# Kernel optimization log

Measured on AMD Instinct MI355X. Metric: run time of the kernel, lower is better.

Reference implementation:

```python
"""One inference step (DEPTH layers) of a hybrid causal decoder: parallel head groups
(Conformer convolution group + RWKV-7 time-mix group) sharing one combined input projection
and one output projection, then cross-attention into 256 memory tokens, then a gated
ConvFFN; every sub-layer is sandwich RMS-normalised.

Inputs
  x_prompt      (BATCH, SEQ, D_MODEL)          new sequences, positions 0..SEQ-1
  x_sample      (DEC_BATCH, DEC_SEQ, D_MODEL)  new tokens at positions PAST_LEN..PAST_LEN+DEC_SEQ-1
  cache_mem_k   (DEPTH, DEC_BATCH, N_MEM, XA_HEADS, XA_HEAD_DIM)  memory keys (contiguous)
  cache_mem_v   (DEPTH, DEC_BATCH, N_MEM, XA_HEADS, XA_HEAD_DIM)  memory values (contiguous)
  state_conv    (DEPTH, DEC_BATCH, CONV_WIDTH-1, C_CONV)          last 30 GLU outputs (conv group)
  state_shift   (DEPTH, DEC_BATCH, N_RWKV_COLS)                   previous token's projected RWKV columns
  state_wkv     (DEPTH, DEC_BATCH, RWKV_HEADS, RWKV_HEAD_DIM, RWKV_HEAD_DIM)  RWKV-7 matrix state [value, key]
  state_ffn     (DEPTH, DEC_BATCH, FFN_CONV_WIDTH-1, 2*D_FF)      last 2 up-projected FFN rows
  mem_prompt    (BATCH, N_MEM, D_MODEL)        memory tokens of the prompt requests
  then per-layer weights with a leading DEPTH axis.

Output tuple
  (y_prompt (BATCH,SEQ,D_MODEL), y_sample (DEC_BATCH,DEC_SEQ,D_MODEL),
   new_conv_prompt (DEPTH,BATCH,CONV_WIDTH-1,C_CONV), new_conv_sample (DEPTH,DEC_BATCH,CONV_WIDTH-1,C_CONV),
   new_shift_prompt (DEPTH,BATCH,N_RWKV_COLS), new_shift_sample (DEPTH,DEC_BATCH,N_RWKV_COLS),
   new_wkv_prompt (DEPTH,BATCH,H,N,N), new_wkv_sample (DEPTH,DEC_BATCH,H,N,N),
   new_ffn_prompt (DEPTH,BATCH,FFN_CONV_WIDTH-1,2*D_FF), new_ffn_sample (DEPTH,DEC_BATCH,FFN_CONV_WIDTH-1,2*D_FF),
   new_mem_k_prompt (DEPTH,BATCH,N_MEM,XA_HEADS,XA_HEAD_DIM), new_mem_v_prompt (same))
"""
import jax, jax.numpy as jnp
from jax import lax

D_MODEL = 2048
BATCH = 4
SEQ = 2048
DEPTH = 1
DEC_BATCH = 128
DEC_SEQ = 8

MIX_WIDTH = D_MODEL
C_CONV = MIX_WIDTH // 2
CONV_WIDTH = 31
RWKV_HEAD_DIM = 64
RWKV_WIDTH = MIX_WIDTH - C_CONV
RWKV_HEADS = RWKV_WIDTH // RWKV_HEAD_DIM
DECAY_LORA = 96
A_LORA = 96
GATE_LORA = 256
N_RWKV_COLS = 3 * RWKV_WIDTH + DECAY_LORA + A_LORA + GATE_LORA
N_IN_COLS = 2 * C_CONV + N_RWKV_COLS
N_MEM = 256
XA_HEADS = 4
XA_HEAD_DIM = D_MODEL // XA_HEADS
D_FF = 11 * D_MODEL // 4
FFN_CONV_WIDTH = 3
RMS_EPS = 1e-6
LN_EPS = 1e-5
GN_EPS = 64e-5


def rms_norm(x, g):
    xf = x.astype(jnp.float32)
    y = xf * lax.rsqrt(jnp.mean(xf * xf, axis=-1, keepdims=True) + RMS_EPS)
    return (y * g.astype(jnp.float32)).astype(x.dtype)


def layer_norm(x, g, b):
    xf = x.astype(jnp.float32)
    mu = jnp.mean(xf, axis=-1, keepdims=True)
    var = jnp.mean(jnp.square(xf - mu), axis=-1, keepdims=True)
    y = (xf - mu) * lax.rsqrt(var + LN_EPS) * g.astype(jnp.float32) + b.astype(jnp.float32)
    return y.astype(x.dtype)


def causal_dwconv(u, past, w, bias):
    k = w.shape[0]
    t = u.shape[1]
    full = jnp.concatenate([past.astype(u.dtype), u], axis=1)
    wf = w.astype(jnp.float32)
    acc = bias.astype(jnp.float32)
    for j in range(k):
        acc = acc + full[:, j:j + t].astype(jnp.float32) * wf[j]
    return acc.astype(u.dtype), full[:, t:]


def wkv_step(S, inp):
    r, w, k, v, a, b = inp
    sa = jnp.einsum('bhij,bhj->bhi', S, a)
    S = S * w[:, :, None, :] + sa[..., None] * b[:, :, None, :] + v[..., None] * k[:, :, None, :]
    y = jnp.einsum('bhij,bhj->bhi', S, r)
    return S, y


def rwkv7_mix(xs, wkv, p):
    f32 = jnp.float32
    b_, t_ = xs.shape[:2]
    W = RWKV_WIDTH
    heads = lambda z: z.reshape(b_, t_, RWKV_HEADS, RWKV_HEAD_DIM)
    r = xs[..., :W].astype(f32)
    k = xs[..., W:2 * W].astype(f32)
    v = xs[..., 2 * W:3 * W].astype(f32)
    o = 3 * W
    wd = xs[..., o:o + DECAY_LORA]
    ad = xs[..., o + DECAY_LORA:o + DECAY_LORA + A_LORA]
    gd = xs[..., o + DECAY_LORA + A_LORA:]
    w_log = -jax.nn.softplus(-(p['w0'] + jnp.tanh(wd) @ p['w_lora']).astype(f32)) - 0.5
    decay = jnp.exp(-jnp.exp(w_log))
    a = jax.nn.sigmoid((p['a0'] + ad @ p['a_lora']).astype(f32))
    g = (jax.nn.sigmoid(gd) @ p['g_lora']).astype(f32)
    kk = heads(k * p['k_k'].astype(f32))
    kk = kk / jnp.maximum(jnp.sqrt(jnp.sum(kk * kk, axis=-1, keepdims=True)), 1e-12)
    k = k * (1.0 + (a - 1.0) * p['k_a'].astype(f32))
    rh, kh, vh, ah = heads(r), heads(k), heads(v), heads(a)
    seq = tuple(jnp.moveaxis(z, 1, 0) for z in (rh, heads(decay), kh, vh, -kk, kk * ah))
    S_new, ys = lax.scan(wkv_step, wkv.astype(f32), seq)
    y = jnp.moveaxis(ys, 0, 1)
    mu = jnp.mean(y, axis=-1, keepdims=True)
    var = jnp.mean(jnp.square(y - mu), axis=-1, keepdims=True)
    yn = ((y - mu) * lax.rsqrt(var + GN_EPS)).reshape(b_, t_, W)
    yn = yn * p['ln_x_g'].astype(f32) + p['ln_x_b'].astype(f32)
    bonus = jnp.sum(rh * kh * heads(jnp.broadcast_to(p['r_k'].astype(f32), r.shape)), axis=-1, keepdims=True) * vh
    out = (yn + bonus.reshape(b_, t_, W)) * g
    return out.astype(xs.dtype), S_new


def memory_kv(mem, p):
    b_ = mem.shape[0]
    m = rms_norm(mem, p['norm_mem'])
    k = (m @ p['w_k']).reshape(b_, N_MEM, XA_HEADS, XA_HEAD_DIM)
    v = (m @ p['w_v']).reshape(b_, N_MEM, XA_HEADS, XA_HEAD_DIM)
    return k, v


def trunk_layer(x, mem_k, mem_v, conv_buf, shift, wkv, ffn_buf, p):
    b_, t_ = x.shape[:2]
    h = rms_norm(x, p['norm_mix_pre'])
    proj = h @ p['w_in']
    glu = proj[..., :C_CONV] * jax.nn.sigmoid(proj[..., C_CONV:2 * C_CONV])
    cv, new_conv = causal_dwconv(glu, conv_buf, p['conv_dw'], p['conv_dw_b'])
    cv = jax.nn.silu(layer_norm(cv, p['conv_ln_g'], p['conv_ln_b']))
    pr = proj[..., 2 * C_CONV:]
    prev = jnp.concatenate([shift[:, None].astype(pr.dtype), pr[:, :-1]], axis=1)
    xs = pr + (prev - pr) * p['rwkv_mu']
    new_shift = pr[:, -1]
    rw, new_wkv = rwkv7_mix(xs, wkv, p)
    mix = jnp.concatenate([cv, rw.astype(cv.dtype)], axis=-1) @ p['w_out']
    x = x + rms_norm(mix, p['norm_mix_post'])
    h = rms_norm(x, p['norm_xa_pre'])
    q = (h @ p['w_q']).reshape(b_, t_, XA_HEADS, XA_HEAD_DIM)
    s = jnp.einsum('bthd,bmhd->bhtm', q, mem_k.astype(q.dtype)).astype(jnp.float32) * (XA_HEAD_DIM ** -0.5)
    attn = jax.nn.softmax(s, axis=-1).astype(x.dtype)
    o = jnp.einsum('bhtm,bmhd->bthd', attn, mem_v.astype(x.dtype)).reshape(b_, t_, XA_HEADS * XA_HEAD_DIM)
    x = x + rms_norm(o @ p['w_o'], p['norm_xa_post'])
    h = rms_norm(x, p['norm_ffn_pre'])
    up = h @ p['w_up']
    uc, new_ffn = causal_dwconv(up, ffn_buf, p['ffn_dw'], p['ffn_dw_b'])
    act = jax.nn.silu(uc[..., :D_FF]) * uc[..., D_FF:]
    x = x + rms_norm(act @ p['w_down'], p['norm_ffn_post'])
    return x, new_conv, new_shift, new_wkv, new_ffn


def setup_inputs(seed: int = 0) -> dict:
    key = jax.random.key(seed)
    ks = iter(jax.random.split(key, 64))
    nrm = lambda shape, s=1.0: jax.random.normal(next(ks), shape, jnp.float32) * s
    gain = lambda n: 1.0 + nrm((DEPTH, n), 0.05)
    L = DEPTH
    return {
        'x_prompt': nrm((BATCH, SEQ, D_MODEL)),
        'x_sample': nrm((DEC_BATCH, DEC_SEQ, D_MODEL)),
        'cache_mem_k': nrm((L, DEC_BATCH, N_MEM, XA_HEADS, XA_HEAD_DIM)),
        'cache_mem_v': nrm((L, DEC_BATCH, N_MEM, XA_HEADS, XA_HEAD_DIM)),
        'state_conv': nrm((L, DEC_BATCH, CONV_WIDTH - 1, C_CONV), 0.5),
        'state_shift': nrm((L, DEC_BATCH, N_RWKV_COLS)),
        'state_wkv': nrm((L, DEC_BATCH, RWKV_HEADS, RWKV_HEAD_DIM, RWKV_HEAD_DIM), 0.1),
        'state_ffn': nrm((L, DEC_BATCH, FFN_CONV_WIDTH - 1, 2 * D_FF)),
        'mem_prompt': nrm((BATCH, N_MEM, D_MODEL)),
        'norm_mix_pre': gain(D_MODEL),
        'w_in': nrm((L, D_MODEL, N_IN_COLS), D_MODEL ** -0.5),
        'conv_dw': nrm((L, CONV_WIDTH, C_CONV), CONV_WIDTH ** -0.5),
        'conv_dw_b': nrm((L, C_CONV), 0.02),
        'conv_ln_g': gain(C_CONV),
        'conv_ln_b': nrm((L, C_CONV), 0.02),
        'rwkv_mu': jax.random.uniform(next(ks), (L, N_RWKV_COLS), jnp.float32),
        'w0': jax.random.uniform(next(ks), (L, RWKV_WIDTH), jnp.float32, -6.0, 1.0),
        'w_lora': nrm((L, DECAY_LORA, RWKV_WIDTH), 0.1 * DECAY_LORA ** -0.5),
        'a0': nrm((L, RWKV_WIDTH), 0.1),
        'a_lora': nrm((L, A_LORA, RWKV_WIDTH), 0.1 * A_LORA ** -0.5),
        'g_lora': nrm((L, GATE_LORA, RWKV_WIDTH), GATE_LORA ** -0.5),
        'k_k': 0.85 + nrm((L, RWKV_WIDTH), 0.05),
        'k_a': 1.0 + nrm((L, RWKV_WIDTH), 0.05),
        'r_k': nrm((L, RWKV_WIDTH), 0.1),
        'ln_x_g': gain(RWKV_WIDTH),
        'ln_x_b': nrm((L, RWKV_WIDTH), 0.02),
        'w_out': nrm((L, MIX_WIDTH, D_MODEL), MIX_WIDTH ** -0.5),
        'norm_mix_post': gain(D_MODEL),
        'norm_xa_pre': gain(D_MODEL),
        'norm_mem': gain(D_MODEL),
        'w_q': nrm((L, D_MODEL, XA_HEADS * XA_HEAD_DIM), D_MODEL ** -0.5),
        'w_k': nrm((L, D_MODEL, XA_HEADS * XA_HEAD_DIM), D_MODEL ** -0.5),
        'w_v': nrm((L, D_MODEL, XA_HEADS * XA_HEAD_DIM), D_MODEL ** -0.5),
        'w_o': nrm((L, XA_HEADS * XA_HEAD_DIM, D_MODEL), (XA_HEADS * XA_HEAD_DIM) ** -0.5),
        'norm_xa_post': gain(D_MODEL),
        'norm_ffn_pre': gain(D_MODEL),
        'w_up': nrm((L, D_MODEL, 2 * D_FF), D_MODEL ** -0.5),
        'ffn_dw': nrm((L, FFN_CONV_WIDTH, 2 * D_FF), FFN_CONV_WIDTH ** -0.5),
        'ffn_dw_b': nrm((L, 2 * D_FF), 0.02),
        'w_down': nrm((L, D_FF, D_MODEL), D_FF ** -0.5),
        'norm_ffn_post': gain(D_MODEL),
    }


def reference(x_prompt, x_sample, cache_mem_k, cache_mem_v, state_conv, state_shift, state_wkv, state_ffn,
              mem_prompt, norm_mix_pre, w_in, conv_dw, conv_dw_b, conv_ln_g, conv_ln_b, rwkv_mu, w0, w_lora,
              a0, a_lora, g_lora, k_k, k_a, r_k, ln_x_g, ln_x_b, w_out, norm_mix_post, norm_xa_pre, norm_mem,
              w_q, w_k, w_v, w_o, norm_xa_post, norm_ffn_pre, w_up, ffn_dw, ffn_dw_b, w_down, norm_ffn_post):
    bp = x_prompt.shape[0]
    dt = x_prompt.dtype
    yp, ys = x_prompt, x_sample
    conv_p, conv_s, shift_p, shift_s, wkv_p, wkv_s, ffn_p, ffn_s, memk_p, memv_p = ([] for _ in range(10))
    for l in range(DEPTH):
        p = {'norm_mix_pre': norm_mix_pre[l], 'w_in': w_in[l], 'conv_dw': conv_dw[l], 'conv_dw_b': conv_dw_b[l],
             'conv_ln_g': conv_ln_g[l], 'conv_ln_b': conv_ln_b[l], 'rwkv_mu': rwkv_mu[l], 'w0': w0[l],
             'w_lora': w_lora[l], 'a0': a0[l], 'a_lora': a_lora[l], 'g_lora': g_lora[l], 'k_k': k_k[l],
             'k_a': k_a[l], 'r_k': r_k[l], 'ln_x_g': ln_x_g[l], 'ln_x_b': ln_x_b[l], 'w_out': w_out[l],
             'norm_mix_post': norm_mix_post[l], 'norm_xa_pre': norm_xa_pre[l], 'norm_mem': norm_mem[l],
             'w_q': w_q[l], 'w_k': w_k[l], 'w_v': w_v[l], 'w_o': w_o[l], 'norm_xa_post': norm_xa_post[l],
             'norm_ffn_pre': norm_ffn_pre[l], 'w_up': w_up[l], 'ffn_dw': ffn_dw[l], 'ffn_dw_b': ffn_dw_b[l],
             'w_down': w_down[l], 'norm_ffn_post': norm_ffn_post[l]}
        mk, mv = memory_kv(mem_prompt, p)
        yp, c1, s1, w1, f1 = trunk_layer(
            yp, mk, mv,
            jnp.zeros((bp, CONV_WIDTH - 1, C_CONV), dt),
            jnp.zeros((bp, N_RWKV_COLS), dt),
            jnp.zeros((bp, RWKV_HEADS, RWKV_HEAD_DIM, RWKV_HEAD_DIM), jnp.float32),
            jnp.zeros((bp, FFN_CONV_WIDTH - 1, 2 * D_FF), dt), p)
        ys, c2, s2, w2, f2 = trunk_layer(ys, cache_mem_k[l], cache_mem_v[l], state_conv[l], state_shift[l],
                                         state_wkv[l], state_ffn[l], p)
        conv_p.append(c1); conv_s.append(c2); shift_p.append(s1); shift_s.append(s2)
        wkv_p.append(w1); wkv_s.append(w2); ffn_p.append(f1); ffn_s.append(f2)
        memk_p.append(mk); memv_p.append(mv)
    return (yp, ys, jnp.stack(conv_p), jnp.stack(conv_s), jnp.stack(shift_p), jnp.stack(shift_s),
            jnp.stack(wkv_p), jnp.stack(wkv_s), jnp.stack(ffn_p), jnp.stack(ffn_s),
            jnp.stack(memk_p), jnp.stack(memv_p))
```

## Files before the change

### kernel.hip

```cpp
#include <hip/hip_runtime.h>
#include <hip/hip_cooperative_groups.h>
#include <cstdio>
#include <cstdint>
namespace cg = cooperative_groups;
constexpr int D = 2048, MP = 8192, MS = 1024, M = MP + MS, SEQ = 2048, TS = 8, NBP = 4, NBS = 128;
constexpr int CC = 1024, CW = 31, RW = 1024, RH = 16, HD = 64;
constexpr int NRC = 3520, NRCP = 3584, NINP = 5632;
constexpr int NMEM = 256, XH = 4, XD = 512, DFF = 5632, DFF2 = 11264;
namespace pg8 {
#define PG8_LAS __attribute__((address_space(3)))
typedef unsigned short bf16_t;
typedef short bf16x8 __attribute__((ext_vector_type(8)));
typedef float f32x4 __attribute__((ext_vector_type(4)));
typedef unsigned u32x4 __attribute__((ext_vector_type(4)));
constexpr int BM = 256, BK = 64, HALF = 128, HTB = HALF * BK * 2  , STAGE_BYTES = 8 * HTB, NXCD = 8, WGM = 8;

__host__ __device__ __forceinline__ int lds_byte(int r, int c) { const int st = (r >> 4) * 2 + (c >> 5), rr = r & 15, cc = c & 31, ob = rr * 64 + cc * 2; return st * 1024 + (ob ^ (((ob >> 9) & 1) << 5)); }
__host__ __device__ __forceinline__ void stage_rc(int b, int& R, int& C) { const int st = b / 1024, sb = b % 1024, swz = sb ^ (((sb >> 9) & 1) << 5); R = (st >> 1) * 16 + swz / 64; C = (st & 1) * 32 + (swz % 64) / 2; }
__host__ __device__ __forceinline__ int perm32(int rho) { const int n = rho >> 4, i = rho & 15; return 8 * (i >> 2) + 4 * n + (i & 3); }

struct Unit { int pm, pn; };
struct Gemm { const bf16_t* A; const bf16_t* Bt; int M, N, K; };

struct StaticOrder {
    int nM, nN, nwg, G, c;
    __host__ __device__ void init(int M, int N, int G_, int c_) { nM = M / BM; nN = N / BM; nwg = nM * nN; G = G_; c = c_; }
    __host__ __device__ bool next(int i, Unit& u) const {
        const long L = (long)i * G + c; if (L >= nwg) return false;
        int wgid = (int)L; { const int q = nwg / NXCD, r = nwg % NXCD, xcd = wgid % NXCD, off = wgid / NXCD; wgid = (xcd < r ? xcd * (q + 1) : r * (q + 1) + (xcd - r) * q) + off; }
        const int nig = WGM * nN, gid = wgid / nig, fm = gid * WGM, gsz = (nM - fm) < WGM ? (nM - fm) : WGM;
        u.pm = fm + ((wgid % nig) % gsz); u.pn = (wgid % nig) / gsz; return true;
    }
    __device__ __forceinline__ void a_ready(const Unit&) const {}
    __device__ __forceinline__ void done(const Unit&) const {}
};

__device__ __forceinline__ unsigned cvt_pk_bf16(float lo, float hi) { unsigned r; asm volatile("v_cvt_pk_bf16_f32 %0, %1, %2" : "=v"(r) : "v"(lo), "v"(hi)); return r; }
typedef float f32x2 __attribute__((ext_vector_type(2)));
typedef unsigned u32x2 __attribute__((ext_vector_type(2)));
struct EpiIn {
    static constexpr bool PERM = true, AFTER_DRAIN = false;
    bf16_t* glu; bf16_t* pr; float* oconv_p; float* oconv_s; float* oshift_p; float* oshift_s;
    __device__ __forceinline__ void operator()(const f32x4 (&acc)[2][2][4][2], const Unit& u, int wr, int wc, int fr, int fq) const {
        const int row0 = u.pm * BM + wr * 64 + fr;
        if (u.pn < 8) {
#pragma unroll
            for (int ai = 0; ai < 2; ++ai)
#pragma unroll
                for (int m = 0; m < 4; ++m) {
                    const int row = row0 + ai * HALF + m * 16;
                    float* cdst = nullptr;
                    if (row < MP) { const int t = row & (SEQ - 1); if (t >= SEQ - 30) cdst = oconv_p + (size_t)((row >> 11) * 30 + (t - (SEQ - 30))) * CC; }
                    else { const int rs = row - MP; cdst = oconv_s + (size_t)((rs >> 3) * 30 + 22 + (rs & 7)) * CC; }
#pragma unroll
                    for (int bj = 0; bj < 2; ++bj) {
                        const int cgl = 16 * (8 * u.pn + 4 * bj + wc) + 4 * fq;
                        const f32x4 a = acc[ai][bj][m][0], g = acc[ai][bj][m][1];
                        f32x4 v;
#pragma unroll
                        for (int e = 0; e < 4; ++e) v[e] = a[e] / (1.0f + __expf(-g[e]));
                        u32x2 w; w.x = cvt_pk_bf16(v[0], v[1]); w.y = cvt_pk_bf16(v[2], v[3]);
                        *(u32x2*)(glu + (size_t)row * CC + cgl) = w;
                        if (cdst) *(f32x4*)(cdst + cgl) = v;
                    }
                }
        } else {
#pragma unroll
            for (int ai = 0; ai < 2; ++ai)
#pragma unroll
                for (int m = 0; m < 4; ++m) {
                    const int row = row0 + ai * HALF + m * 16;
                    float* sdst = nullptr;
                    if (row < MP) { if ((row & (SEQ - 1)) == SEQ - 1) sdst = oshift_p + (size_t)(row >> 11) * NRC; }
                    else { const int rs = row - MP; if ((rs & 7) == 7) sdst = oshift_s + (size_t)(rs >> 3) * NRC; }
#pragma unroll
                    for (int bj = 0; bj < 2; ++bj) {
                        const int jj0 = 256 * (u.pn - 8) + 128 * bj + 32 * wc + 8 * fq;
                        const f32x4 v0 = acc[ai][bj][m][0], v1 = acc[ai][bj][m][1];
                        u32x4 w; w.x = cvt_pk_bf16(v0[0], v0[1]); w.y = cvt_pk_bf16(v0[2], v0[3]); w.z = cvt_pk_bf16(v1[0], v1[1]); w.w = cvt_pk_bf16(v1[2], v1[3]);
                        *(u32x4*)(pr + (size_t)row * NRCP + jj0) = w;
                        if (sdst && jj0 < NRC) { *(f32x4*)(sdst + jj0) = v0; *(f32x4*)(sdst + jj0 + 4) = v1; }
                    }
                }
        }
    }
};
struct EpiKV {
    static constexpr bool PERM = false, AFTER_DRAIN = false;
    float* ok; float* ov; bf16_t* kb; bf16_t* vt;
    __device__ __forceinline__ void operator()(const f32x4 (&acc)[2][2][4][2], const Unit& u, int wr, int wc, int fr, int fq) const {
        const int row0 = u.pm * BM + wr * 64 + fr;
#pragma unroll
        for (int ai = 0; ai < 2; ++ai)
#pragma unroll
            for (int m = 0; m < 4; ++m) {
                const int r = row0 + ai * HALF + m * 16;
#pragma unroll
                for (int bj = 0; bj < 2; ++bj)
#pragma unroll
                    for (int n = 0; n < 2; ++n) {
                        const int c = 256 * u.pn + 128 * bj + 32 * wc + 16 * n + 4 * fq;
                        const f32x4 v = acc[ai][bj][m][n];
                        if (u.pn < 8) {
                            *(f32x4*)(ok + (size_t)r * 2048 + c) = v;
                            u32x2 w; w.x = cvt_pk_bf16(v[0], v[1]); w.y = cvt_pk_bf16(v[2], v[3]);
                            *(u32x2*)(kb + (size_t)r * 2048 + c) = w;
                        } else {
                            const int cv = c - 2048;
                            *(f32x4*)(ov + (size_t)r * 2048 + cv) = v;
                            const int b = r >> 8, key = r & 255, h = cv >> 9, d = cv & 511;
                            bf16_t* dst = vt + ((size_t)((b * 4 + h) * 512 + d)) * 256 + key;
                            const unsigned w0 = cvt_pk_bf16(v[0], v[1]), w1 = cvt_pk_bf16(v[2], v[3]);
                            dst[0] = (bf16_t)(w0 & 0xffffu); dst[256] = (bf16_t)(w0 >> 16); dst[512] = (bf16_t)(w1 & 0xffffu); dst[768] = (bf16_t)(w1 >> 16);
                        }
                    }
            }
    }
};
struct EpiF32 {
    static constexpr bool PERM = false, AFTER_DRAIN = false;
    float* C; int ldc;
    __device__ __forceinline__ void operator()(const f32x4 (&acc)[2][2][4][2], const Unit& u, int wr, int wc, int fr, int fq) const {
        const int row0 = u.pm * BM + wr * 64 + fr, col0 = u.pn * BM + wc * 32 + 4 * fq;
#pragma unroll
        for (int ai = 0; ai < 2; ++ai)
#pragma unroll
            for (int m = 0; m < 4; ++m) { float* rowp = C + (size_t)(row0 + ai * HALF + m * 16) * ldc + col0;
#pragma unroll
                for (int bj = 0; bj < 2; ++bj)
#pragma unroll
                    for (int n = 0; n < 2; ++n) *(f32x4*)(rowp + bj * HALF + n * 16) = acc[ai][bj][m][n]; }
    }
};
struct EpiBf16S {
    static constexpr bool PERM = true, AFTER_DRAIN = false;
    bf16_t* O; int ldc; float scale; float* f;
    __device__ __forceinline__ void operator()(const f32x4 (&acc)[2][2][4][2], const Unit& u, int wr, int wc, int fr, int fq) const {
        const int row0 = u.pm * BM + wr * 64 + fr, col0 = u.pn * BM + wc * 32 + 8 * fq;
#pragma unroll
        for (int ai = 0; ai < 2; ++ai)
#pragma unroll
            for (int m = 0; m < 4; ++m) {
                const int row = row0 + ai * HALF + m * 16;
                long foff = -1;
                if (f) {
                    if (row < MP) { const int t = row & (SEQ - 1); if (t >= SEQ - 2) foff = (long)((row >> 11) * 2 + (t - (SEQ - 2))) * DFF2; }
                    else { const int rs = row - MP, t = rs & 7; if (t >= 6) foff = (long)(NBP * 2 + (rs >> 3) * 2 + (t - 6)) * DFF2; }
                }
                float* fdst = f + (foff < 0 ? 0 : foff);
                bf16_t* rowp = O + (size_t)row * ldc + col0;
#pragma unroll
                for (int bj = 0; bj < 2; ++bj) {
                    const f32x4 v0 = acc[ai][bj][m][0] * scale, v1 = acc[ai][bj][m][1] * scale;
                    u32x4 w; w.x = cvt_pk_bf16(v0[0], v0[1]); w.y = cvt_pk_bf16(v0[2], v0[3]); w.z = cvt_pk_bf16(v1[0], v1[1]); w.w = cvt_pk_bf16(v1[2], v1[3]);
                    *(u32x4*)(rowp + bj * HALF) = w;
                    if (foff >= 0) { *(f32x4*)(fdst + col0 + bj * HALF) = v0; *(f32x4*)(fdst + col0 + bj * HALF + 4) = v1; }
                }
            }
    }
};

template <class Epi, class Sched, bool ALIGN_EPI = false, bool SP2 = false>
__device__ __forceinline__ void gemm_phase(PG8_LAS unsigned char* lds, const Gemm g, const Sched& S, const Epi& E) {
    int tid_ = threadIdx.x; asm volatile("" : "+v"(tid_));
    const int tid = tid_, wid = __builtin_amdgcn_readfirstlane(tid >> 6), lane = tid & 63, wr = wid >> 2, wc = wid & 3, fr = lane & 15, fq = lane >> 4;
    const int K = g.K, nt = K / BK;
    unsigned voffA[2], voffB[2];
#pragma unroll
    for (int i = 0; i < 2; ++i) { int R, C; stage_rc(tid * 16 + i * 8192, R, C); const int Rb = Epi::PERM ? ((R & ~31) + perm32(R & 31)) : R;
        voffA[i] = (unsigned)(R * K + C) * 2u; voffB[i] = (unsigned)(Rb * K + C) * 2u; }
    const size_t kstep = (size_t)(BK * 2);
    const size_t hstep = (size_t)HALF * K * 2;
    const size_t tstep = 2 * hstep;
    const unsigned ldsw = (unsigned)wid * 1024u;
    const int aoff = lds_byte(wr * 64 + fr, fq * 8), boff = lds_byte(wc * 32 + fr, fq * 8);
#define PG8_SA(b, h) (((b) * 2 + (h)) * HTB)
#define PG8_SB(b, h) ((4 + (b) * 2 + (h)) * HTB)
#define PG8_STAGE(bufoff, gbase, voff) do { _Pragma("unroll") for (int _i = 0; _i < 2; ++_i) \
        __builtin_amdgcn_global_load_lds((const unsigned*)((const char*)(gbase) + (voff)[_i]), (PG8_LAS unsigned*)(lds + (bufoff) + ldsw + _i * 8192), 16, 0, 0); } while (0)
#define PG8_LDA(dst, b, h) do { _Pragma("unroll") for (int m = 0; m < 4; ++m) _Pragma("unroll") for (int k = 0; k < 2; ++k) dst[m][k] = *(const PG8_LAS bf16x8*)(lds + PG8_SA(b, h) + aoff + m * 2048 + k * 1024); } while (0)
#define PG8_LDB(dst, b, h) do { _Pragma("unroll") for (int n = 0; n < 2; ++n) _Pragma("unroll") for (int k = 0; k < 2; ++k) dst[n][k] = *(const PG8_LAS bf16x8*)(lds + PG8_SB(b, h) + boff + n * 2048 + k * 1024); } while (0)
#define PG8_MMA(ai, bj, At, Bt) do { __builtin_amdgcn_s_setprio(1); _Pragma("unroll") for (int m = 0; m < 4; ++m) _Pragma("unroll") for (int n = 0; n < 2; ++n) _Pragma("unroll") for (int k = 0; k < 2; ++k) \
        acc[ai][bj][m][n] = __builtin_amdgcn_mfma_f32_16x16x32_bf16(Bt[n][k], At[m][k], acc[ai][bj][m][n], 0, 0, 0); __builtin_amdgcn_s_setprio(0); } while (0)
#define PG8_WAIT_V(n) asm volatile("s_waitcnt vmcnt(" #n ")" ::: "memory")
#define PG8_WAIT_L(n) asm volatile("s_waitcnt lgkmcnt(" #n ")" ::: "memory")
#define PG8_BAR __builtin_amdgcn_s_barrier()
#define PG8_SCHED __builtin_amdgcn_sched_barrier(0)
    Unit cur, nxt; int ui = 0;
    if (!S.next(0, cur)) return;
    f32x4 acc[2][2][4][2];
#pragma unroll
    for (int a = 0; a < 2; ++a)
#pragma unroll
        for (int b = 0; b < 2; ++b)
#pragma unroll
            for (int m = 0; m < 4; ++m)
#pragma unroll
                for (int n = 0; n < 2; ++n) acc[a][b][m][n] = (f32x4){0.f, 0.f, 0.f, 0.f};
    bf16x8 At[4][2], B0[2][2], B1[2][2];
    const char* cA = (const char*)g.A + (size_t)cur.pm * tstep; const char* cB = (const char*)g.Bt + (size_t)cur.pn * tstep;
    S.a_ready(cur);
    if constexpr (SP2) {
        PG8_STAGE(PG8_SB(0, 0), cB, voffB); PG8_STAGE(PG8_SB(0, 1), cB + hstep, voffB); PG8_STAGE(PG8_SA(0, 0), cA, voffA); PG8_STAGE(PG8_SA(0, 1), cA + hstep, voffA);
        if (wr == 1) PG8_BAR;
        PG8_WAIT_V(2); PG8_BAR;
        PG8_STAGE(PG8_SB(1, 0), cB + kstep, voffB); PG8_STAGE(PG8_SA(1, 0), cA + kstep, voffA); PG8_STAGE(PG8_SB(1, 1), cB + hstep + kstep, voffB);
        PG8_WAIT_V(6); PG8_BAR;
    } else {
        PG8_STAGE(PG8_SB(0, 0), cB, voffB); PG8_STAGE(PG8_SA(0, 0), cA, voffA); PG8_STAGE(PG8_SB(0, 1), cB + hstep, voffB); PG8_STAGE(PG8_SA(0, 1), cA + hstep, voffA);
        if (wr == 1) PG8_BAR;
        PG8_WAIT_V(4); PG8_BAR;
        PG8_STAGE(PG8_SB(1, 0), cB + kstep, voffB); PG8_STAGE(PG8_SA(1, 0), cA + kstep, voffA); PG8_STAGE(PG8_SB(1, 1), cB + hstep + kstep, voffB);
        PG8_WAIT_V(6); PG8_BAR;
    }
    for (;;) {
        const bool has_next = S.next(ui + 1, nxt);
        const char* nA = has_next ? (const char*)g.A + (size_t)nxt.pm * tstep : cA; const char* nB = has_next ? (const char*)g.Bt + (size_t)nxt.pn * tstep : cB;
        for (int t = 0; t < nt; t += 2) {
            const bool last = (t == nt - 2);
            const char* a1 = cA + (size_t)(t + 1) * kstep;
            const char* a2 = last ? nA : cA + (size_t)(t + 2) * kstep; const char* b2 = last ? nB : cB + (size_t)(t + 2) * kstep;
            const char* a3 = a2 + kstep; const char* b3 = b2 + kstep;
            if (last && has_next) S.a_ready(nxt);
            if constexpr (SP2) {
            PG8_LDB(B0, 0, 0); PG8_LDB(B1, 0, 1); PG8_SCHED; PG8_LDA(At, 0, 0); PG8_STAGE(PG8_SA(1, 1), a1 + hstep, voffA);
            PG8_WAIT_V(8); PG8_WAIT_L(0); PG8_BAR; PG8_MMA(0, 0, At, B0); PG8_MMA(0, 1, At, B1); PG8_BAR; PG8_SCHED;
            PG8_LDA(At, 0, 1); PG8_STAGE(PG8_SB(0, 0), b2, voffB); PG8_STAGE(PG8_SB(0, 1), b2 + hstep, voffB); PG8_STAGE(PG8_SA(0, 0), a2, voffA);
            PG8_WAIT_V(8); PG8_WAIT_L(0); PG8_BAR; PG8_MMA(1, 0, At, B0); PG8_MMA(1, 1, At, B1); PG8_BAR; PG8_SCHED;
            PG8_LDB(B0, 1, 0); PG8_LDB(B1, 1, 1); PG8_SCHED; PG8_LDA(At, 1, 0); PG8_STAGE(PG8_SA(0, 1), a2 + hstep, voffA);
            PG8_WAIT_V(8); PG8_WAIT_L(0); PG8_BAR; PG8_MMA(0, 0, At, B0); PG8_MMA(0, 1, At, B1); PG8_BAR; PG8_SCHED;
            PG8_LDA(At, 1, 1); PG8_STAGE(PG8_SB(1, 0), b3, voffB); PG8_STAGE(PG8_SB(1, 1), b3 + hstep, voffB); PG8_STAGE(PG8_SA(1, 0), a3, voffA);
            PG8_WAIT_V(8); PG8_WAIT_L(0); PG8_BAR; PG8_MMA(1, 0, At, B0); PG8_MMA(1, 1, At, B1); PG8_BAR; PG8_SCHED;
            } else {
            PG8_LDB(B0, 0, 0); PG8_SCHED; PG8_LDA(At, 0, 0); PG8_STAGE(PG8_SA(1, 1), a1 + hstep, voffA);
            PG8_WAIT_L(8); PG8_BAR; PG8_WAIT_L(0); PG8_MMA(0, 0, At, B0); PG8_BAR; PG8_SCHED;
            PG8_LDB(B1, 0, 1); PG8_STAGE(PG8_SB(0, 0), b2, voffB);
            PG8_BAR; PG8_WAIT_L(0); PG8_MMA(0, 1, At, B1); PG8_BAR;
            PG8_LDA(At, 0, 1); PG8_STAGE(PG8_SA(0, 0), a2, voffA);
            PG8_BAR; PG8_WAIT_L(0); PG8_MMA(1, 0, At, B0); PG8_BAR; PG8_SCHED;
            PG8_STAGE(PG8_SB(0, 1), b2 + hstep, voffB);
            PG8_WAIT_V(6); PG8_BAR; PG8_MMA(1, 1, At, B1); PG8_BAR;
            PG8_LDB(B0, 1, 0); PG8_SCHED; PG8_LDA(At, 1, 0); PG8_STAGE(PG8_SA(0, 1), a2 + hstep, voffA);
            PG8_WAIT_L(8); PG8_BAR; PG8_WAIT_L(0); PG8_MMA(0, 0, At, B0); PG8_BAR; PG8_SCHED;
            PG8_LDB(B1, 1, 1); PG8_STAGE(PG8_SB(1, 0), b3, voffB);
            PG8_BAR; PG8_WAIT_L(0); PG8_MMA(0, 1, At, B1); PG8_BAR;
            PG8_LDA(At, 1, 1); PG8_STAGE(PG8_SA(1, 0), a3, voffA);
            PG8_BAR; PG8_WAIT_L(0); PG8_MMA(1, 0, At, B0); PG8_BAR; PG8_SCHED;
            PG8_STAGE(PG8_SB(1, 1), b3 + hstep, voffB);
            PG8_WAIT_V(6); PG8_BAR; PG8_MMA(1, 1, At, B1); PG8_BAR;
            }
        }
        if constexpr (ALIGN_EPI) { if (wr == 0) PG8_BAR; }
        if constexpr (!Epi::AFTER_DRAIN) { E(acc, cur, wr, wc, fr, fq); S.done(cur); }
        if (!has_next) break;
#pragma unroll
        for (int a = 0; a < 2; ++a)
#pragma unroll
            for (int b = 0; b < 2; ++b)
#pragma unroll
                for (int m = 0; m < 4; ++m)
#pragma unroll
                    for (int n = 0; n < 2; ++n) acc[a][b][m][n] = (f32x4){0.f, 0.f, 0.f, 0.f};
        cur = nxt; cA = nA; cB = nB; ++ui;
        if constexpr (ALIGN_EPI) { if (wr == 1) PG8_BAR; }
    }
    PG8_WAIT_V(0);
    if constexpr (!ALIGN_EPI) { if (wr == 0) PG8_BAR; }
    PG8_BAR;
    if constexpr (Epi::AFTER_DRAIN) { E.fused(acc, cur, wr, wc, fr, fq, lds, wid, lane); S.done(cur); }
#undef PG8_SA
#undef PG8_SB
#undef PG8_STAGE
#undef PG8_LDA
#undef PG8_LDB
#undef PG8_MMA
#undef PG8_WAIT_V
#undef PG8_WAIT_L
#undef PG8_BAR
#undef PG8_SCHED
}
}
#ifndef PG8_SP2
#define PG8_SP2 true
#endif
#ifndef PG8_ALIGN
#define PG8_ALIGN true
#endif
#define LAS __attribute__((address_space(3)))
typedef unsigned short bf16;
typedef unsigned v4u __attribute__((ext_vector_type(4)));
typedef unsigned v2u __attribute__((ext_vector_type(2)));
typedef float f32x4 __attribute__((ext_vector_type(4)));
typedef float f32x2 __attribute__((ext_vector_type(2)));
typedef short bf16x8 __attribute__((ext_vector_type(8)));
constexpr int NT = 512;
constexpr int LDS_BYTES = 147456;
constexpr int NPHASE = 15;

constexpr size_t MiB = 1u << 20;
constexpr size_t WS_WIN = 1 * MiB, WS_WKV = 23 * MiB, WS_WOUT = 39 * MiB, WS_WQ = 47 * MiB, WS_WO = 55 * MiB, WS_WUP = 63 * MiB, WS_WDN = 107 * MiB;
constexpr size_t WS_LW = 129 * MiB, WS_LA = 129 * MiB + 256 * 1024, WS_LG = 129 * MiB + 512 * 1024;
constexpr size_t WS_HB = 130 * MiB, WS_MB = 166 * MiB, WS_A2 = 170 * MiB, WS_MIX = 206 * MiB, WS_X1 = 278 * MiB, WS_Q = 350 * MiB, WS_O = 386 * MiB;
constexpr size_t WS_KB = 422 * MiB, WS_VT = 426 * MiB, WS_Y = 430 * MiB, WS_G = 466 * MiB, WS_BON = 502 * MiB;
constexpr size_t WS_SHB = 818 * MiB;
constexpr size_t WS_SI = 503 * MiB, SI_STRIDE = 36 * MiB;
constexpr size_t WS_UP = 503 * MiB;
constexpr size_t WS_GLU = 719 * MiB, WS_PR = 737 * MiB;
constexpr size_t WS_ACT = 719 * MiB;
constexpr size_t WS_END = 820 * MiB;
constexpr size_t O_YP = 0, O_YS = 16777216, O_CP = 18874368, O_CS = 18997248, O_SP = 22929408, O_SS = 22943488, O_WP = 23394048, O_WS = 23656192,
                 O_FP = 32044800, O_FS = 32134912, O_MK = 35018496, O_MV = 37115648, O_END = 39212800;

enum { I_XP = 0, I_XS, I_CK, I_CV, I_SCONV, I_SSHIFT, I_SWKV, I_SFFN, I_MEM, I_NMIXPRE, I_WIN, I_CDW, I_CDWB, I_CLNG, I_CLNB, I_MU, I_W0, I_WLORA, I_A0, I_ALORA,
       I_GLORA, I_KK, I_KA, I_RK, I_LNXG, I_LNXB, I_WOUT, I_NMIXPOST, I_NXAPRE, I_NMEM, I_WQ, I_WK, I_WV, I_WO, I_NXAPOST, I_NFFNPRE, I_WUP, I_FDW, I_FDWB, I_WDOWN,
       I_NFFNPOST, N_IN };

struct Params { const float* in[N_IN]; float* out; unsigned char* ws; int ph_lo, ph_hi; };

__device__ __forceinline__ unsigned f2bf(float f) { unsigned u = __builtin_bit_cast(unsigned, f); return (u + 0x7fffu + ((u >> 16) & 1u)) >> 16; }
__device__ __forceinline__ unsigned pk2(float lo, float hi) { return f2bf(lo) | (f2bf(hi) << 16); }
__device__ __forceinline__ float bflo(unsigned u) { return __builtin_bit_cast(float, u << 16); }
__device__ __forceinline__ float bfhi(unsigned u) { return __builtin_bit_cast(float, u & 0xffff0000u); }
__device__ __forceinline__ float wave_sum(float v) {
#pragma unroll
    for (int o = 1; o < 64; o <<= 1) v += __shfl_xor(v, o);
    return v;
}
__device__ __forceinline__ float wave_max(float v) {
#pragma unroll
    for (int o = 1; o < 64; o <<= 1) v = fmaxf(v, __shfl_xor(v, o));
    return v;
}
__device__ __forceinline__ float sigm(float x) { return 1.0f / (1.0f + __expf(-x)); }
#define LDS_WAIT() asm volatile("s_waitcnt lgkmcnt(0)" ::: "memory")

typedef __attribute__((address_space(1))) unsigned gu32;
#define XB_TMO      128
#define XB_XCNT(j)  (256  + 64 * (j))
#define XB_XSUB(j)  (1280 + 64 * (j))
#define XB_XGEN(j)  (2304 + 64 * (j))
#define XB_TOP      3328
#define XB_TOPGEN   3392
#define XCD_BAR_WORDS 3456
#define XB_SPIN_CAP (1u << 18)

__device__ __forceinline__ unsigned xb_ld(unsigned* p)              { return __hip_atomic_load(p, __ATOMIC_RELAXED, __HIP_MEMORY_SCOPE_AGENT); }
__device__ __forceinline__ unsigned xb_add(unsigned* p, unsigned v) { return __hip_atomic_fetch_add(p, v, __ATOMIC_RELAXED, __HIP_MEMORY_SCOPE_AGENT); }
__device__ __forceinline__ unsigned xb_xcc_id() { return (unsigned)__builtin_amdgcn_s_getreg((3 << 11) | 20) & 0xFu; }
#define XB_SPIN(cond, bar) do { unsigned _sp = 0; while (cond) { __builtin_amdgcn_s_sleep(1); \
    if ((++_sp & 255u) == 0u) { if (xb_ld(&(bar)[XB_TMO])) break; if (_sp > XB_SPIN_CAP) { atomicAdd(&(bar)[XB_TMO], 1u); break; } } } } while (0)

struct XcdBarrier {
    unsigned* bar; unsigned x;
    volatile LAS unsigned* st;
};

__device__ __forceinline__ XcdBarrier xcd_barrier_post(unsigned* bar, volatile LAS unsigned* st) {
    XcdBarrier b; b.bar = bar; b.x = xb_xcc_id(); b.st = st;
    if (threadIdx.x == 0) (void)xb_add(&bar[XB_XCNT(b.x)], 1u);
    return b;
}
__device__ __forceinline__ void xcd_barrier_complete(unsigned* bar, unsigned x, unsigned& nloc, unsigned& nx) {
    const unsigned G = gridDim.x * gridDim.y * gridDim.z;
    unsigned sum, cnt, mine, sp = 0u;
    for (;;) {
        sum = 0u; cnt = 0u; mine = 0u;
#pragma unroll
        for (unsigned j = 0; j < 16; ++j) { const unsigned c = xb_ld(&bar[XB_XCNT(j)]); sum += c; cnt += (c > 0u) ? 1u : 0u; mine = (j == x) ? c : mine; }
        if (sum == G) break;
        __builtin_amdgcn_s_sleep(1);
        if ((++sp & 255u) == 0u) { if (xb_ld(&bar[XB_TMO])) break; if (sp > XB_SPIN_CAP) { atomicAdd(&bar[XB_TMO], 1u); break; } }
    }
    nloc = mine > 0u ? mine : 1u; nx = cnt > 0u ? cnt : 1u;
}

__device__ __forceinline__ void xcd_barrier(const XcdBarrier& b) {
    asm volatile("s_waitcnt vmcnt(0)" ::: "memory");
    __syncthreads();
    if (threadIdx.x == 0) {
        unsigned* bar = b.bar;
        __builtin_amdgcn_s_waitcnt(0);
        unsigned nloc = b.st[0], nx = b.st[1];
        if (nloc == 0u) { xcd_barrier_complete(bar, b.x, nloc, nx); b.st[0] = nloc; b.st[1] = nx; }
        const unsigned old = xb_add(&bar[XB_XSUB(b.x)], 1u);
        const unsigned gen = old / nloc;
        if (old + 1u == (gen + 1u) * nloc) {
            __builtin_amdgcn_fence(__ATOMIC_RELEASE, "agent");
            asm volatile("s_waitcnt vmcnt(0)" ::: "memory");
            const unsigned og = xb_add(&bar[XB_TOP], 1u);
            const unsigned tg = og / nx;
            if (og + 1u == (tg + 1u) * nx) xb_add(&bar[XB_TOPGEN], 1u);
            else XB_SPIN(xb_ld(&bar[XB_TOPGEN]) == tg, bar);
            __builtin_amdgcn_fence(__ATOMIC_ACQUIRE, "agent");
            xb_add(&bar[XB_XGEN(b.x)], 1u);
            asm volatile("s_waitcnt vmcnt(0)" ::: "memory");
        } else {
            XB_SPIN(xb_ld(&bar[XB_XGEN(b.x)]) == gen, bar);
            __builtin_amdgcn_fence(__ATOMIC_ACQUIRE, "agent");
            asm volatile("s_waitcnt vmcnt(0)" ::: "memory");
        }
    }
    __syncthreads();
}

constexpr int MISC_OFF = LDS_BYTES - 64;
struct Ctx { int tid, lane, wave, bid, G, gw, NGW; };
__device__ __forceinline__ unsigned char* wsbase(const Params& P) { unsigned char* w = P.ws; asm volatile("" : "+s"(w)); return w; }
__device__ __forceinline__ const float* inp(const Params& P, int i) { int z; asm volatile("s_mov_b32 %0, 0" : "=s"(z)); return P.in[i + z]; }

template <class ColMap>
__device__ __forceinline__ void transpose_item(const float* __restrict__ W, int K, int N, bf16* __restrict__ WT, int kb, int jb, int lane, ColMap cm) {
    const int kr = lane >> 4, l16 = lane & 15, k0 = 64 * kb + 16 * kr, j = 64 * jb + 4 * l16;
    const int sc = cm(j);
    f32x4 v[16];
    if (sc >= 0) {
        const float* src = W + (size_t)k0 * N + sc;
#pragma unroll
        for (int q = 0; q < 16; ++q) v[q] = __builtin_nontemporal_load((const f32x4*)(src + (size_t)q * N));
    } else {
#pragma unroll
        for (int q = 0; q < 16; ++q) v[q] = (f32x4){0.f, 0.f, 0.f, 0.f};
    }
#pragma unroll
    for (int e = 0; e < 4; ++e) {
        bf16* dst = WT + (size_t)(j + e) * K + k0;
        v4u o0, o1;
        o0.x = pk2(v[0][e], v[1][e]); o0.y = pk2(v[2][e], v[3][e]); o0.z = pk2(v[4][e], v[5][e]); o0.w = pk2(v[6][e], v[7][e]);
        o1.x = pk2(v[8][e], v[9][e]); o1.y = pk2(v[10][e], v[11][e]); o1.z = pk2(v[12][e], v[13][e]); o1.w = pk2(v[14][e], v[15][e]);
        *(v4u*)dst = o0; *(v4u*)(dst + 8) = o1;
    }
}
struct MapId { __device__ __forceinline__ int operator()(int j) const { return j; } };
struct MapIn {
    __device__ __forceinline__ int operator()(int j) const {
        if (j < 2048) { const int g = j >> 5, q = (j >> 3) & 3, n = (j >> 2) & 1, e = j & 3; return n * 1024 + 16 * g + 4 * q + e; }
        const int jj = j - 2048; return jj < NRC ? 2048 + jj : -1;
    }
};
__device__ __forceinline__ void rms_row_bf16(const float* __restrict__ xrow, const float* __restrict__ g, bf16* __restrict__ orow, int lane) {
    f32x4 v[8]; float s = 0.f;
#pragma unroll
    for (int j = 0; j < 8; ++j) { v[j] = *(const f32x4*)(xrow + 4 * (lane + 64 * j)); s += (v[j][0] * v[j][0] + v[j][1] * v[j][1]) + (v[j][2] * v[j][2] + v[j][3] * v[j][3]); }
    const float r = rsqrtf(wave_sum(s) * (1.0f / 2048.0f) + 1e-6f);
#pragma unroll
    for (int j = 0; j < 8; ++j) { const f32x4 gg = *(const f32x4*)(g + 4 * (lane + 64 * j));
        v2u o; o.x = pk2(v[j][0] * r * gg[0], v[j][1] * r * gg[1]); o.y = pk2(v[j][2] * r * gg[2], v[j][3] * r * gg[3]);
        *(v2u*)(orow + 4 * (lane + 64 * j)) = o; }
}
__device__ __forceinline__ void p0_prologue(const Params& P, const Ctx& C, LAS unsigned char* lds) {
    unsigned char* ws = wsbase(P);
    constexpr int I_IN = 32 * 88, I_SQ = 32 * 32, I_UP = 32 * 176, I_DN = 88 * 32;
    constexpr int NITEMS = I_IN + 5 * I_SQ + I_UP + I_DN;
    for (int it = C.gw; it < NITEMS; it += C.NGW) {
        int r = it;
        if (r < I_IN) { transpose_item(inp(P, I_WIN), 2048, 5568, (bf16*)(ws + WS_WIN), r / 88, r % 88, C.lane, MapIn()); continue; } r -= I_IN;
        if (r < I_SQ) { transpose_item(inp(P, I_WK), 2048, 2048, (bf16*)(ws + WS_WKV), r / 32, r % 32, C.lane, MapId()); continue; } r -= I_SQ;
        if (r < I_SQ) { transpose_item(inp(P, I_WV), 2048, 2048, (bf16*)(ws + WS_WKV) + (size_t)2048 * 2048, r / 32, r % 32, C.lane, MapId()); continue; } r -= I_SQ;
        if (r < I_SQ) { transpose_item(inp(P, I_WOUT), 2048, 2048, (bf16*)(ws + WS_WOUT), r / 32, r % 32, C.lane, MapId()); continue; } r -= I_SQ;
        if (r < I_SQ) { transpose_item(inp(P, I_WQ), 2048, 2048, (bf16*)(ws + WS_WQ), r / 32, r % 32, C.lane, MapId()); continue; } r -= I_SQ;
        if (r < I_SQ) { transpose_item(inp(P, I_WO), 2048, 2048, (bf16*)(ws + WS_WO), r / 32, r % 32, C.lane, MapId()); continue; } r -= I_SQ;
        if (r < I_UP) { transpose_item(inp(P, I_WUP), 2048, 11264, (bf16*)(ws + WS_WUP), r / 176, r % 176, C.lane, MapId()); continue; } r -= I_UP;
        transpose_item(inp(P, I_WDOWN), 5632, 2048, (bf16*)(ws + WS_WDN), r / 32, r % 32, C.lane, MapId());
    }
    const int gt = C.bid * NT + C.tid, ngt = C.G * NT;
    { bf16* d = (bf16*)(ws + WS_LW); const float* s = inp(P, I_WLORA); for (int i = gt; i < 1024 * 96; i += ngt) { const int n = i / 96, k = i - n * 96; d[i] = (bf16)f2bf(s[k * 1024 + n]); } }
    { bf16* d = (bf16*)(ws + WS_LA); const float* s = inp(P, I_ALORA); for (int i = gt; i < 1024 * 96; i += ngt) { const int n = i / 96, k = i - n * 96; d[i] = (bf16)f2bf(s[k * 1024 + n]); } }
    { bf16* d = (bf16*)(ws + WS_LG); const float* s = inp(P, I_GLORA); for (int i = gt; i < 1024 * 256; i += ngt) { const int n = i >> 8, k = i & 255; d[i] = (bf16)f2bf(s[k * 1024 + n]); } }
    for (int m = C.gw; m < M + 1024; m += C.NGW) {
        if (m < M) { const float* xr = m < MP ? inp(P, I_XP) + (size_t)m * D : inp(P, I_XS) + (size_t)(m - MP) * D; rms_row_bf16(xr, inp(P, I_NMIXPRE), (bf16*)(ws + WS_HB) + (size_t)m * D, C.lane); }
        else { const int r = m - M; rms_row_bf16(inp(P, I_MEM) + (size_t)r * D, inp(P, I_NMEM), (bf16*)(ws + WS_MB) + (size_t)r * D, C.lane); }
    }
    { bf16* d = (bf16*)(ws + WS_SHB); const float* sp = inp(P, I_SSHIFT);
      for (int i = gt; i < (NBS + 1) * NRCP; i += ngt) { const int b = i / NRCP, c = i - b * NRCP; d[i] = (b < NBS && c < NRC) ? (bf16)f2bf(sp[(size_t)b * NRC + c]) : (bf16)0; } }
    { const f32x4* s = (const f32x4*)inp(P, I_SCONV); f32x4* d = (f32x4*)(P.out + O_CS);
      for (int i = gt; i < NBS * 22 * 256; i += ngt) { const int b = i / (22 * 256), r = i - b * (22 * 256); d[(size_t)b * 30 * 256 + r] = s[(size_t)b * 30 * 256 + 8 * 256 + r]; } }
}

template <int R>
__device__ __forceinline__ void conv_task(const Params& P, const Ctx& C, LAS unsigned char* lds, int grow0  , int t0  , int sb  ) {
    unsigned char* ws = wsbase(P);
    const bf16* glu = (const bf16*)(ws + WS_GLU);
    LAS unsigned* st = (LAS unsigned*)lds;
    LAS float* red = (LAS float*)(lds + 98304);
    constexpr int NR = R + 30;
    const float* sconv = inp(P, I_SCONV); const float* cdw = inp(P, I_CDW);
    for (int p = C.tid; p < NR * 128; p += NT) {
        const int rr = p >> 7, ch = p & 127; const int t = t0 - 30 + rr;
        v4u v = (v4u){0u, 0u, 0u, 0u};
        if (t >= 0) v = *(const v4u*)(glu + (size_t)(grow0 - 30 + rr) * CC + ch * 8);
        else if (sb >= 0) { const float* s = sconv + ((size_t)sb * 30 + rr) * CC + ch * 8;
            const f32x4 a = *(const f32x4*)s, b = *(const f32x4*)(s + 4); v.x = pk2(a[0], a[1]); v.y = pk2(a[2], a[3]); v.z = pk2(b[0], b[1]); v.w = pk2(b[2], b[3]); }
        *(LAS v4u*)(st + rr * 512 + ch * 4) = v;
    }
    const int c = 2 * C.tid;
    f32x2 w[31];
#pragma unroll
    for (int j = 0; j < 31; ++j) w[j] = *(const f32x2*)(cdw + j * CC + c);
    const f32x2 bias = *(const f32x2*)(inp(P, I_CDWB) + c);
    f32x2 acc[R];
#pragma unroll
    for (int r = 0; r < R; ++r) acc[r] = bias;
    __syncthreads();
#pragma unroll
    for (int rr = 0; rr < NR; ++rr) {
        if ((rr & 3) == 0) asm volatile("" ::: "memory");
        const unsigned u = st[rr * 512 + C.tid]; const float x0 = bflo(u), x1 = bfhi(u);
#pragma unroll
        for (int r = 0; r < R; ++r) { const int j = rr - r; if (j >= 0 && j < 31) { acc[r][0] += x0 * w[j][0]; acc[r][1] += x1 * w[j][1]; } }
    }
    float s[R];
#pragma unroll
    for (int r = 0; r < R; ++r) s[r] = wave_sum(acc[r][0] + acc[r][1]);
    if (C.lane == 0) {
#pragma unroll
        for (int r = 0; r < R; ++r) red[C.wave * 16 + r] = s[r]; }
    __syncthreads();
    float mean[R];
#pragma unroll
    for (int r = 0; r < R; ++r) { float t = 0.f;
#pragma unroll
        for (int wv = 0; wv < 8; ++wv) t += red[wv * 16 + r];
        mean[r] = t * (1.0f / 1024.0f); }
    __syncthreads();
#pragma unroll
    for (int r = 0; r < R; ++r) { const float d0 = acc[r][0] - mean[r], d1 = acc[r][1] - mean[r]; acc[r][0] = d0; acc[r][1] = d1; s[r] = wave_sum(d0 * d0 + d1 * d1); }
    if (C.lane == 0) {
#pragma unroll
        for (int r = 0; r < R; ++r) red[C.wave * 16 + r] = s[r]; }
    __syncthreads();
    const f32x2 lg = *(const f32x2*)(inp(P, I_CLNG) + c), lb = *(const f32x2*)(inp(P, I_CLNB) + c);
    bf16* a2 = (bf16*)(ws + WS_A2);
#pragma unroll
    for (int r = 0; r < R; ++r) { float t = 0.f;
#pragma unroll
        for (int wv = 0; wv < 8; ++wv) t += red[wv * 16 + r];
        const float rstd = rsqrtf(t * (1.0f / 1024.0f) + 1e-5f);
        float y0 = acc[r][0] * rstd * lg[0] + lb[0], y1 = acc[r][1] * rstd * lg[1] + lb[1];
        y0 = y0 * sigm(y0); y1 = y1 * sigm(y1);
        *(unsigned*)(a2 + (size_t)(grow0 + r) * D + c) = pk2(y0, y1); }
    __syncthreads();
}

#define XS8(col_, xs_) do { const v4u cu_ = *(const v4u*)(curp + (col_)); const v4u pu_ = *(const v4u*)(prvp + (col_)); \
        const f32x4 m0_ = *(const f32x4*)(mup + (col_)), m1_ = *(const f32x4*)(mup + (col_) + 4); float c_, p_; \
        c_ = bflo(cu_.x); p_ = bflo(pu_.x); xs_[0] = c_ + (p_ - c_) * m0_[0]; c_ = bfhi(cu_.x); p_ = bfhi(pu_.x); xs_[1] = c_ + (p_ - c_) * m0_[1]; \
        c_ = bflo(cu_.y); p_ = bflo(pu_.y); xs_[2] = c_ + (p_ - c_) * m0_[2]; c_ = bfhi(cu_.y); p_ = bfhi(pu_.y); xs_[3] = c_ + (p_ - c_) * m0_[3]; \
        c_ = bflo(cu_.z); p_ = bflo(pu_.z); xs_[4] = c_ + (p_ - c_) * m1_[0]; c_ = bfhi(cu_.z); p_ = bfhi(pu_.z); xs_[5] = c_ + (p_ - c_) * m1_[1]; \
        c_ = bflo(cu_.w); p_ = bflo(pu_.w); xs_[6] = c_ + (p_ - c_) * m1_[2]; c_ = bfhi(cu_.w); p_ = bfhi(pu_.w); xs_[7] = c_ + (p_ - c_) * m1_[3]; } while (0)
#define XS4(col_, xs_) do { const v2u cu_ = *(const v2u*)(curp + (col_)); const v2u pu_ = *(const v2u*)(prvp + (col_)); const f32x4 m0_ = *(const f32x4*)(mup + (col_)); float c_, p_; \
        c_ = bflo(cu_.x); p_ = bflo(pu_.x); xs_[0] = c_ + (p_ - c_) * m0_[0]; c_ = bfhi(cu_.x); p_ = bfhi(pu_.x); xs_[1] = c_ + (p_ - c_) * m0_[1]; \
        c_ = bflo(cu_.y); p_ = bflo(pu_.y); xs_[2] = c_ + (p_ - c_) * m0_[2]; c_ = bfhi(cu_.y); p_ = bfhi(pu_.y); xs_[3] = c_ + (p_ - c_) * m0_[3]; } while (0)
__device__ __forceinline__ bf16x8 pack8(const float (&x)[8]) {
    v4u o; o.x = pk2(x[0], x[1]); o.y = pk2(x[2], x[3]); o.z = pk2(x[4], x[5]); o.w = pk2(x[6], x[7]);
    return __builtin_bit_cast(bf16x8, o);
}
__device__ __forceinline__ float tanh_fast(float x) { return 1.0f - 2.0f / (1.0f + __expf(2.0f * x)); }
__device__ __forceinline__ void prep_wave(const Params& P, int rowbase, int h, int lane) {
    const int fr = lane & 15, fq = lane >> 4, row = rowbase + fr;
    unsigned char* ws = wsbase(P);
    const bf16* curp = (const bf16*)(ws + WS_PR) + (size_t)row * NRCP;
    const bf16* prvp = curp - NRCP;
    if (row < MP) { if ((row & (SEQ - 1)) == 0) prvp = (const bf16*)(ws + WS_SHB) + (size_t)NBS * NRCP; }
    else { const int rs = row - MP; if ((rs & 7) == 0) prvp = (const bf16*)(ws + WS_SHB) + (size_t)(rs >> 3) * NRCP; }
    const float* mup = inp(P, I_MU); const float* pkk = inp(P, I_KK); const float* pa0 = inp(P, I_A0); const float* pw0 = inp(P, I_W0); const float* pka = inp(P, I_KA); const float* prk = inp(P, I_RK);
    const bf16* lw = (const bf16*)(ws + WS_LW); const bf16* la = (const bf16*)(ws + WS_LA); const bf16* lg = (const bf16*)(ws + WS_LG);
    const f32x4 z4 = (f32x4){0.f, 0.f, 0.f, 0.f};
    f32x4 accW[4] = {z4, z4, z4, z4}, accA[4] = {z4, z4, z4, z4}, accG[4] = {z4, z4, z4, z4};
    {   bf16x8 A[3];
#pragma unroll
        for (int s = 0; s < 3; ++s) { float xs[8]; XS8(3072 + 32 * s + 8 * fq, xs);
#pragma unroll
            for (int e = 0; e < 8; ++e) xs[e] = tanh_fast(xs[e]);
            A[s] = pack8(xs); }
#pragma unroll
        for (int nt = 0; nt < 4; ++nt)
#pragma unroll
            for (int s = 0; s < 3; ++s) { if (s == 0) asm volatile("" ::: "memory"); const bf16x8 b = *(const bf16x8*)(lw + (size_t)(h * 64 + 16 * nt + fr) * 96 + 32 * s + 8 * fq); accW[nt] = __builtin_amdgcn_mfma_f32_16x16x32_bf16(b, A[s], accW[nt], 0, 0, 0); }
    }
    {   bf16x8 A[3];
#pragma unroll
        for (int s = 0; s < 3; ++s) { float xs[8]; XS8(3168 + 32 * s + 8 * fq, xs); A[s] = pack8(xs); }
#pragma unroll
        for (int nt = 0; nt < 4; ++nt)
#pragma unroll
            for (int s = 0; s < 3; ++s) { if (s == 0) asm volatile("" ::: "memory"); const bf16x8 b = *(const bf16x8*)(la + (size_t)(h * 64 + 16 * nt + fr) * 96 + 32 * s + 8 * fq); accA[nt] = __builtin_amdgcn_mfma_f32_16x16x32_bf16(b, A[s], accA[nt], 0, 0, 0); }
    }
    {   bf16x8 A[8];
#pragma unroll
        for (int s = 0; s < 8; ++s) { float xs[8]; XS8(3264 + 32 * s + 8 * fq, xs);
#pragma unroll
            for (int e = 0; e < 8; ++e) xs[e] = sigm(xs[e]);
            A[s] = pack8(xs); }
#pragma unroll
        for (int nt = 0; nt < 4; ++nt)
#pragma unroll
            for (int s = 0; s < 8; ++s) { if (s == 0) asm volatile("" ::: "memory"); const bf16x8 b = *(const bf16x8*)(lg + (size_t)(h * 64 + 16 * nt + fr) * 256 + 32 * s + 8 * fq); accG[nt] = __builtin_amdgcn_mfma_f32_16x16x32_bf16(b, A[s], accG[nt], 0, 0, 0); }
    }
    float xk[4][4];
    float ss = 0.f;
#pragma unroll
    for (int nt = 0; nt < 4; ++nt) {
        const int c = h * 64 + 16 * nt + 4 * fq;
        XS4(1024 + c, xk[nt]);
        const f32x4 kkw = *(const f32x4*)(pkk + c);
#pragma unroll
        for (int e = 0; e < 4; ++e) { const float t = xk[nt][e] * kkw[e]; ss += t * t; }
    }
    ss += __shfl_xor(ss, 16); ss += __shfl_xor(ss, 32);
    const float inv = 1.0f / fmaxf(sqrtf(ss), 1e-12f);
    float bon = 0.f;
    float* SI = (float*)(ws + WS_SI); constexpr size_t SS = SI_STRIDE / 4;
#pragma unroll
    for (int nt = 0; nt < 4; ++nt) {
        const int c = h * 64 + 16 * nt + 4 * fq; const size_t o = (size_t)row * RW + c;
        asm volatile("" ::: "memory");
        float xr[4], xv[4];
        XS4(c, xr); XS4(2048 + c, xv);
        const f32x4 w0 = *(const f32x4*)(pw0 + c), ka = *(const f32x4*)(pka + c), rk = *(const f32x4*)(prk + c);
        const f32x4 kkw = *(const f32x4*)(pkk + c), a0 = *(const f32x4*)(pa0 + c);
        f32x4 vr, vw, vk, vv, va, vb;
#pragma unroll
        for (int e = 0; e < 4; ++e) {
            const float ee = 0.6065306597126334f * sigm(w0[e] + accW[nt][e]);
            vw[e] = __expf(-ee);
            const float a = sigm(a0[e] + accA[nt][e]);
            const float kn = xk[nt][e] * kkw[e] * inv;
            const float k2 = xk[nt][e] * (1.0f + (a - 1.0f) * ka[e]);
            vr[e] = xr[e]; vk[e] = k2; vv[e] = xv[e]; va[e] = -kn; vb[e] = kn * a;
            bon += xr[e] * k2 * rk[e];
        }
        *(f32x4*)(SI + 0 * SS + o) = vr; *(f32x4*)(SI + 1 * SS + o) = vw; *(f32x4*)(SI + 2 * SS + o) = vk;
        *(f32x4*)(SI + 3 * SS + o) = vv; *(f32x4*)(SI + 4 * SS + o) = va; *(f32x4*)(SI + 5 * SS + o) = vb;
        *(f32x4*)((float*)(ws + WS_G) + o) = accG[nt];
    }
    bon += __shfl_xor(bon, 16); bon += __shfl_xor(bon, 32);
    if (fq == 0) ((float*)(ws + WS_BON))[(size_t)row * RH + h] = bon;
}

constexpr int TC = 32, STEPF = 5 * 64 + 16, STEPQ = STEPF / 4, CHUNKQ = TC * STEPQ;
template <int CTRL> __device__ __forceinline__ float dppf(float x) { return __builtin_bit_cast(float, __builtin_amdgcn_update_dpp(0, __builtin_bit_cast(int, x), CTRL, 0xF, 0xF, true)); }
__device__ __forceinline__ float allred16(float x) {
    x += dppf<0xB1>(x);
    x += dppf<0x4E>(x);
    x += dppf<0x141>(x);
    x += dppf<0x140>(x);
    return x;
}
#define SCAN_BAR() do { asm volatile("s_waitcnt lgkmcnt(0)" ::: "memory"); __builtin_amdgcn_s_barrier(); asm volatile("" ::: "memory"); } while (0)
#define SCAN_STEP(S01, S23, r4, w4, k4, a4, b4, v, yout) do { \
        f32x2 p2 = S01 * (f32x2){a4[0], a4[1]}; p2 = S23 * (f32x2){a4[2], a4[3]} + p2; \
        const float sa = allred16(p2[0] + p2[1]); const f32x2 sa2 = (f32x2){sa, sa}, v2 = (f32x2){v, v}; \
        f32x2 t01 = v2 * (f32x2){k4[0], k4[1]}, t23 = v2 * (f32x2){k4[2], k4[3]}; \
        t01 = sa2 * (f32x2){b4[0], b4[1]} + t01; t23 = sa2 * (f32x2){b4[2], b4[3]} + t23; \
        S01 = S01 * (f32x2){w4[0], w4[1]} + t01; S23 = S23 * (f32x2){w4[2], w4[3]} + t23; \
        f32x2 q2 = S01 * (f32x2){r4[0], r4[1]}; q2 = S23 * (f32x2){r4[2], r4[3]} + q2; \
        yout = allred16(q2[0] + q2[1]); } while (0)
__device__ __forceinline__ void scan_prompt(const Params& P, const Ctx& C, LAS unsigned char* lds, int chain, int rb) {
    unsigned char* ws = wsbase(P);
    const float* SI = (const float*)(ws + WS_SI); constexpr size_t SS = SI_STRIDE / 4;
    const int b = chain >> 4, h = chain & 15, m0 = b * SEQ;
    LAS float* buf = (LAS float*)lds;
    constexpr int NCH = SEQ / TC;
    if (C.wave >= 4) {
        const int ht = C.tid - 256;
        f32x4 stg[11];
#define SCAN_HLOAD(ck_) do { _Pragma("unroll") for (int q = 0; q < 11; ++q) { const int i4 = ht + q * 256; if (i4 < CHUNKQ) { const int t = i4 / STEPQ, o4 = i4 - t * STEPQ; \
            const size_t rowo = (size_t)(m0 + (ck_) * TC + t) * RW + h * 64; const float* src; \
            if (o4 < 80) { const int vec = o4 >> 4; const int arr = vec < 3 ? vec : vec + 1; src = SI + arr * SS + rowo + 4 * (o4 & 15); } \
            else src = SI + 3 * SS + rowo + rb * 16 + 4 * (o4 - 80); \
            stg[q] = *(const f32x4*)src; } } } while (0)
#define SCAN_HWRITE(ck_) do { LAS f32x4* dst = (LAS f32x4*)(buf + ((ck_) & 1) * (TC * STEPF)); _Pragma("unroll") for (int q = 0; q < 11; ++q) { const int i4 = ht + q * 256; if (i4 < CHUNKQ) dst[i4] = stg[q]; } } while (0)
        SCAN_HLOAD(0); SCAN_HWRITE(0); SCAN_HLOAD(1);
        SCAN_BAR();
        for (int ck = 0; ck < NCH; ++ck) {
            if (ck + 1 < NCH) SCAN_HWRITE(ck + 1);
            if (ck + 2 < NCH) SCAN_HLOAD(ck + 2);
            SCAN_BAR();
        }
#undef SCAN_HLOAD
#undef SCAN_HWRITE
    } else {
        float* Y = (float*)(ws + WS_Y);
        const int rowl = C.lane >> 4, cl = C.lane & 15, irow = rb * 16 + C.wave * 4 + rowl;
        f32x2 S01 = (f32x2){0.f, 0.f}, S23 = (f32x2){0.f, 0.f};
        float yk = 0.f;
        SCAN_BAR();
        for (int ck = 0; ck < NCH; ++ck) {
            const LAS float* cb = buf + (ck & 1) * (TC * STEPF);
            f32x4 r4 = *(const LAS f32x4*)(cb + 0 * 64 + 4 * cl), w4 = *(const LAS f32x4*)(cb + 1 * 64 + 4 * cl), k4 = *(const LAS f32x4*)(cb + 2 * 64 + 4 * cl);
            f32x4 a4 = *(const LAS f32x4*)(cb + 3 * 64 + 4 * cl), b4 = *(const LAS f32x4*)(cb + 4 * 64 + 4 * cl); float v = cb[320 + C.wave * 4 + rowl];
#pragma unroll 4
            for (int t = 0; t < TC; ++t) {
                const LAS float* nb = cb + (t + 1 < TC ? t + 1 : t) * STEPF;
                const f32x4 nr = *(const LAS f32x4*)(nb + 0 * 64 + 4 * cl), nw = *(const LAS f32x4*)(nb + 1 * 64 + 4 * cl), nk = *(const LAS f32x4*)(nb + 2 * 64 + 4 * cl);
                const f32x4 na = *(const LAS f32x4*)(nb + 3 * 64 + 4 * cl), nbb = *(const LAS f32x4*)(nb + 4 * 64 + 4 * cl); const float nv = nb[320 + C.wave * 4 + rowl];
                float y; SCAN_STEP(S01, S23, r4, w4, k4, a4, b4, v, y);
                yk = (cl == (t & 15)) ? y : yk;
                if ((t & 15) == 15) Y[(size_t)(m0 + ck * TC + (t & ~15) + cl) * RW + h * 64 + irow] = yk;
                r4 = nr; w4 = nw; k4 = nk; a4 = na; b4 = nbb; v = nv;
            }
            SCAN_BAR();
        }
        float* so = P.out + O_WP + ((size_t)chain * 64 + irow) * 64 + 4 * cl;
        *(f32x4*)so = (f32x4){S01[0], S01[1], S23[0], S23[1]};
    }
    __syncthreads();
}
__device__ __forceinline__ void scan_sample(const Params& P, const Ctx& C, const float* swkv, int chain, int half) {
    unsigned char* ws = wsbase(P);
    const float* SI = (const float*)(ws + WS_SI); constexpr size_t SS = SI_STRIDE / 4;
    float* Y = (float*)(ws + WS_Y);
    const int b = chain >> 4, h = chain & 15, m0 = MP + 8 * b;
    const int rowl = C.lane >> 4, cl = C.lane & 15, irow = half * 32 + C.wave * 4 + rowl;
    const f32x4 s4 = *(const f32x4*)(swkv + ((size_t)chain * 64 + irow) * 64 + 4 * cl);
    f32x2 S01 = (f32x2){s4[0], s4[1]}, S23 = (f32x2){s4[2], s4[3]};
    float yk = 0.f;
#pragma unroll
    for (int t = 0; t < 8; ++t) {
        const size_t rowo = (size_t)(m0 + t) * RW + h * 64;
        const f32x4 r4 = *(const f32x4*)(SI + 0 * SS + rowo + 4 * cl), w4 = *(const f32x4*)(SI + 1 * SS + rowo + 4 * cl), k4 = *(const f32x4*)(SI + 2 * SS + rowo + 4 * cl);
        const f32x4 a4 = *(const f32x4*)(SI + 4 * SS + rowo + 4 * cl), b4 = *(const f32x4*)(SI + 5 * SS + rowo + 4 * cl); const float v = SI[3 * SS + rowo + irow];
        float y; SCAN_STEP(S01, S23, r4, w4, k4, a4, b4, v, y);
        yk = (cl == t) ? y : yk;
    }
    if (cl < 8) Y[(size_t)(m0 + cl) * RW + h * 64 + irow] = yk;
    *(f32x4*)(P.out + O_WS + ((size_t)chain * 64 + irow) * 64 + 4 * cl) = (f32x4){S01[0], S01[1], S23[0], S23[1]};
}

__device__ __forceinline__ void post_row(const Params& P, int row, int lane) {
    unsigned char* ws = wsbase(P);
    const float* Y = (const float*)(ws + WS_Y) + (size_t)row * RW + 16 * lane;
    const float* V = (const float*)(ws + WS_SI) + 3 * (SI_STRIDE / 4) + (size_t)row * RW + 16 * lane;
    const float* G = (const float*)(ws + WS_G) + (size_t)row * RW + 16 * lane;
    const float bon = ((const float*)(ws + WS_BON))[(size_t)row * RH + (lane >> 2)];
    float y[16], s = 0.f;
#pragma unroll
    for (int q = 0; q < 4; ++q) { const f32x4 t = *(const f32x4*)(Y + 4 * q); y[4 * q] = t[0]; y[4 * q + 1] = t[1]; y[4 * q + 2] = t[2]; y[4 * q + 3] = t[3]; s += (t[0] + t[1]) + (t[2] + t[3]); }
    s += __shfl_xor(s, 1); s += __shfl_xor(s, 2);
    const float mu = s * (1.0f / 64.0f); float q2 = 0.f;
#pragma unroll
    for (int e = 0; e < 16; ++e) { y[e] -= mu; q2 += y[e] * y[e]; }
    q2 += __shfl_xor(q2, 1); q2 += __shfl_xor(q2, 2);
    const float rstd = rsqrtf(q2 * (1.0f / 64.0f) + 64e-5f);
    const float* lg = inp(P, I_LNXG) + 16 * lane; const float* lb = inp(P, I_LNXB) + 16 * lane;
    unsigned o[8];
#pragma unroll
    for (int q = 0; q < 4; ++q) { const f32x4 g4 = *(const f32x4*)(lg + 4 * q), b4 = *(const f32x4*)(lb + 4 * q), v4 = *(const f32x4*)(V + 4 * q), gg = *(const f32x4*)(G + 4 * q);
        float r[4];
#pragma unroll
        for (int e = 0; e < 4; ++e) r[e] = (y[4 * q + e] * rstd * g4[e] + b4[e] + bon * v4[e]) * gg[e];
        o[2 * q] = pk2(r[0], r[1]); o[2 * q + 1] = pk2(r[2], r[3]); }
    bf16* dst = (bf16*)(ws + WS_A2) + (size_t)row * D + 1024 + 16 * lane;
    *(v4u*)dst = (v4u){o[0], o[1], o[2], o[3]}; *(v4u*)(dst + 8) = (v4u){o[4], o[5], o[6], o[7]};
}

__device__ __forceinline__ void rowpass(const float* xa, const float* __restrict__ mix, const float* __restrict__ g1, float* xo,
                                        const float* __restrict__ g2, bf16* __restrict__ hb, int lane) {
    f32x4 mv[8]; float s = 0.f;
#pragma unroll
    for (int j = 0; j < 8; ++j) { mv[j] = *(const f32x4*)(mix + 4 * (lane + 64 * j)); s += (mv[j][0] * mv[j][0] + mv[j][1] * mv[j][1]) + (mv[j][2] * mv[j][2] + mv[j][3] * mv[j][3]); }
    const float r = rsqrtf(wave_sum(s) * (1.0f / 2048.0f) + 1e-6f);
    float s2 = 0.f;
#pragma unroll
    for (int j = 0; j < 8; ++j) { const f32x4 a = *(const f32x4*)(xa + 4 * (lane + 64 * j)), gg = *(const f32x4*)(g1 + 4 * (lane + 64 * j));
        mv[j] = a + mv[j] * r * gg; *(f32x4*)(xo + 4 * (lane + 64 * j)) = mv[j];
        s2 += (mv[j][0] * mv[j][0] + mv[j][1] * mv[j][1]) + (mv[j][2] * mv[j][2] + mv[j][3] * mv[j][3]); }
    if (hb) {
        const float r2 = rsqrtf(wave_sum(s2) * (1.0f / 2048.0f) + 1e-6f);
#pragma unroll
        for (int j = 0; j < 8; ++j) { const f32x4 gg = *(const f32x4*)(g2 + 4 * (lane + 64 * j));
            v2u o; o.x = pk2(mv[j][0] * r2 * gg[0], mv[j][1] * r2 * gg[1]); o.y = pk2(mv[j][2] * r2 * gg[2], mv[j][3] * r2 * gg[3]);
            *(v2u*)(hb + 4 * (lane + 64 * j)) = o; }
    }
}
__device__ __forceinline__ void attn_prompt_task(const Params& P, const Ctx& C, LAS unsigned char* lds, int b, int h, int qt) {
    unsigned char* ws = wsbase(P);
    const bf16* Qg = (const bf16*)(ws + WS_Q); const bf16* Kg = (const bf16*)(ws + WS_KB); const bf16* VTg = (const bf16*)(ws + WS_VT);
    bf16* Og = (bf16*)(ws + WS_O);
    const int fr = C.lane & 15, fq = C.lane >> 4;
    const int qrow = b * SEQ + qt * 128 + C.wave * 16 + fr;
    constexpr int BUFB = 33792;
    bf16x8 Qf[16];
#pragma unroll
    for (int s = 0; s < 16; ++s) Qf[s] = *(const bf16x8*)(Qg + (size_t)qrow * D + h * XD + 32 * s + 8 * fq);
    f32x4 accS[16];
#pragma unroll
    for (int nt = 0; nt < 16; ++nt) accS[nt] = (f32x4){0.f, 0.f, 0.f, 0.f};
    v4u stg[4];
#define ATT_GLOAD(c_) do { if ((c_) < 8) { _Pragma("unroll") for (int i = 0; i < 4; ++i) { const int idx = C.tid + i * NT, key = idx >> 3, ch = idx & 7; \
            stg[i] = *(const v4u*)(Kg + (size_t)(b * NMEM + key) * D + h * XD + (c_) * 64 + ch * 8); } } \
        else { _Pragma("unroll") for (int i = 0; i < 4; ++i) { const int idx = C.tid + i * NT, dd = idx >> 5, ch = idx & 31; \
            stg[i] = *(const v4u*)(VTg + ((size_t)((b * XH + h) * XD + ((c_) - 8) * 64 + dd)) * NMEM + ch * 8); } } } while (0)
#define ATT_SWRITE(c_) do { LAS unsigned char* sbuf = lds + ((c_) & 1) * BUFB; if ((c_) < 8) { _Pragma("unroll") for (int i = 0; i < 4; ++i) { const int idx = C.tid + i * NT, key = idx >> 3, ch = idx & 7; \
            *(LAS v4u*)(sbuf + key * 128 + ((ch ^ (key & 7)) * 16)) = stg[i]; } } \
        else { _Pragma("unroll") for (int i = 0; i < 4; ++i) { const int idx = C.tid + i * NT, dd = idx >> 5, ch = idx & 31; \
            *(LAS v4u*)(sbuf + dd * 528 + ch * 16) = stg[i]; } } } while (0)
    ATT_GLOAD(0); ATT_SWRITE(0); __syncthreads();
    bf16x8 Pf[8];
#pragma unroll
    for (int c = 0; c < 8; ++c) {
        ATT_GLOAD(c + 1);
        const LAS unsigned char* sbuf = lds + (c & 1) * BUFB;
#pragma unroll
        for (int ss = 0; ss < 2; ++ss)
#pragma unroll
            for (int nt = 0; nt < 16; ++nt) {
                const int key = 16 * nt + fr, ch = ss * 4 + fq;
                const bf16x8 kf = *(const LAS bf16x8*)(sbuf + key * 128 + ((ch ^ (key & 7)) * 16));
                accS[nt] = __builtin_amdgcn_mfma_f32_16x16x32_bf16(kf, Qf[2 * c + ss], accS[nt], 0, 0, 0);
            }
        if (c == 7) {
            float mx = -3.0e38f;
#pragma unroll
            for (int nt = 0; nt < 16; ++nt) mx = fmaxf(mx, fmaxf(fmaxf(accS[nt][0], accS[nt][1]), fmaxf(accS[nt][2], accS[nt][3])));
            mx = fmaxf(mx, __shfl_xor(mx, 16)); mx = fmaxf(mx, __shfl_xor(mx, 32));
            float sum = 0.f;
#pragma unroll
            for (int nt = 0; nt < 16; ++nt) {
#pragma unroll
                for (int e = 0; e < 4; ++e) { const float p = exp2f(accS[nt][e] - mx); accS[nt][e] = p; sum += p; } }
            sum += __shfl_xor(sum, 16); sum += __shfl_xor(sum, 32);
            const float inv = 1.0f / sum;
#pragma unroll
            for (int s = 0; s < 8; ++s) { v4u o; o.x = pk2(accS[2 * s][0] * inv, accS[2 * s][1] * inv); o.y = pk2(accS[2 * s][2] * inv, accS[2 * s][3] * inv);
                o.z = pk2(accS[2 * s + 1][0] * inv, accS[2 * s + 1][1] * inv); o.w = pk2(accS[2 * s + 1][2] * inv, accS[2 * s + 1][3] * inv); Pf[s] = __builtin_bit_cast(bf16x8, o); }
        }
        ATT_SWRITE(c + 1);
        __syncthreads();
    }
    for (int c = 8; c < 16; ++c) {
        if (c + 1 < 16) ATT_GLOAD(c + 1);
        const LAS unsigned char* sbuf = lds + (c & 1) * BUFB;
        const int dv = c - 8;
        f32x4 accO[4];
#pragma unroll
        for (int nd = 0; nd < 4; ++nd) accO[nd] = (f32x4){0.f, 0.f, 0.f, 0.f};
#pragma unroll
        for (int s = 0; s < 8; ++s)
#pragma unroll
            for (int nd = 0; nd < 4; ++nd) {
                const LAS unsigned char* rp = sbuf + (nd * 16 + fr) * 528 + (32 * s + 4 * fq) * 2;
                const v2u lo = *(const LAS v2u*)rp, hi = *(const LAS v2u*)(rp + 32);
                const bf16x8 vf = __builtin_bit_cast(bf16x8, ((v4u){lo.x, lo.y, hi.x, hi.y}));
                accO[nd] = __builtin_amdgcn_mfma_f32_16x16x32_bf16(vf, Pf[s], accO[nd], 0, 0, 0);
            }
#pragma unroll
        for (int nd = 0; nd < 4; ++nd) { v2u o; o.x = pk2(accO[nd][0], accO[nd][1]); o.y = pk2(accO[nd][2], accO[nd][3]);
            *(v2u*)(Og + (size_t)qrow * D + h * XD + dv * 64 + nd * 16 + 4 * fq) = o; }
        if (c + 1 < 16) ATT_SWRITE(c + 1);
        __syncthreads();
    }
#undef ATT_GLOAD
#undef ATT_SWRITE
}
__device__ __forceinline__ void attn_sample_task(const Params& P, const Ctx& C, LAS unsigned char* lds, int b, int h) {
    unsigned char* ws = wsbase(P);
    const bf16* Qg = (const bf16*)(ws + WS_Q); bf16* Og = (bf16*)(ws + WS_O);
    const float* CK = inp(P, I_CK); const float* CV = inp(P, I_CV);
    LAS float* sS = (LAS float*)lds;
    LAS float* sP = (LAS float*)(lds + 8192);
    const int row0 = MP + 8 * b;
    float qv[8][8];
#pragma unroll
    for (int q = 0; q < 8; ++q) { const bf16* qp = Qg + (size_t)(row0 + q) * D + h * XD;
        const v2u a = *(const v2u*)(qp + 4 * C.lane), c2 = *(const v2u*)(qp + 256 + 4 * C.lane);
        qv[q][0] = bflo(a.x); qv[q][1] = bfhi(a.x); qv[q][2] = bflo(a.y); qv[q][3] = bfhi(a.y); qv[q][4] = bflo(c2.x); qv[q][5] = bfhi(c2.x); qv[q][6] = bflo(c2.y); qv[q][7] = bfhi(c2.y); }
    for (int k0 = 0; k0 < 32; k0 += 4) {
        f32x4 ka[4], kb2[4];
#pragma unroll
        for (int u = 0; u < 4; ++u) { const float* kp = CK + ((size_t)(b * NMEM + C.wave * 32 + k0 + u) * XH + h) * XD; ka[u] = *(const f32x4*)(kp + 4 * C.lane); kb2[u] = *(const f32x4*)(kp + 256 + 4 * C.lane); }
#pragma unroll
        for (int u = 0; u < 4; ++u) {
            float part[8];
#pragma unroll
            for (int q = 0; q < 8; ++q) part[q] = (qv[q][0] * ka[u][0] + qv[q][1] * ka[u][1]) + (qv[q][2] * ka[u][2] + qv[q][3] * ka[u][3]) + (qv[q][4] * kb2[u][0] + qv[q][5] * kb2[u][1]) + (qv[q][6] * kb2[u][2] + qv[q][7] * kb2[u][3]);
#pragma unroll
            for (int q = 0; q < 8; ++q) part[q] = wave_sum(part[q]);
            if (C.lane == 0) {
#pragma unroll
                for (int q = 0; q < 8; ++q) sS[q * 256 + C.wave * 32 + k0 + u] = part[q]; }
        }
    }
    __syncthreads();
    {
        const int q = C.wave; const f32x4 s4 = *(const LAS f32x4*)(sS + q * 256 + 4 * C.lane);
        const float mx = wave_max(fmaxf(fmaxf(s4[0], s4[1]), fmaxf(s4[2], s4[3])));
        const float p0 = exp2f(s4[0] - mx), p1 = exp2f(s4[1] - mx), p2 = exp2f(s4[2] - mx), p3 = exp2f(s4[3] - mx);
        const float inv = 1.0f / wave_sum((p0 + p1) + (p2 + p3));
        sP[(4 * C.lane + 0) * 8 + q] = p0 * inv; sP[(4 * C.lane + 1) * 8 + q] = p1 * inv; sP[(4 * C.lane + 2) * 8 + q] = p2 * inv; sP[(4 * C.lane + 3) * 8 + q] = p3 * inv;
    }
    __syncthreads();
    float acc[8];
#pragma unroll
    for (int q = 0; q < 8; ++q) acc[q] = 0.f;
    const int d = C.wave * 64 + C.lane;
    for (int k0 = 0; k0 < 256; k0 += 8) {
        float vv[8];
#pragma unroll
        for (int u = 0; u < 8; ++u) vv[u] = CV[((size_t)(b * NMEM + k0 + u) * XH + h) * XD + d];
#pragma unroll
        for (int u = 0; u < 8; ++u) { const f32x4 pa = *(const LAS f32x4*)(sP + (k0 + u) * 8), pb = *(const LAS f32x4*)(sP + (k0 + u) * 8 + 4);
            acc[0] += pa[0] * vv[u]; acc[1] += pa[1] * vv[u]; acc[2] += pa[2] * vv[u]; acc[3] += pa[3] * vv[u];
            acc[4] += pb[0] * vv[u]; acc[5] += pb[1] * vv[u]; acc[6] += pb[2] * vv[u]; acc[7] += pb[3] * vv[u]; }
    }
#pragma unroll
    for (int q = 0; q < 8; ++q) Og[(size_t)(row0 + q) * D + h * XD + d] = (bf16)f2bf(acc[q]);
    __syncthreads();
}

__device__ __forceinline__ void unpack8(const v4u u, float (&x)[8]) { x[0] = bflo(u.x); x[1] = bfhi(u.x); x[2] = bflo(u.y); x[3] = bfhi(u.y); x[4] = bflo(u.z); x[5] = bfhi(u.z); x[6] = bflo(u.w); x[7] = bfhi(u.w); }
__device__ __forceinline__ void ffn_conv_act(const Params& P, const Ctx& C) {
    unsigned char* ws = wsbase(P);
    const bf16* UP = (const bf16*)(ws + WS_UP); bf16* ACT = (bf16*)(ws + WS_ACT);
    const float* FW = inp(P, I_FDW); const float* FB = inp(P, I_FDWB); const float* SF = inp(P, I_SFFN);
    constexpr int NG = DFF / 8;
    constexpr int NRUN = 256 + 128;
    for (int it = C.bid * NT + C.tid; it < NRUN * NG; it += C.G * NT) {
        const int run = it / NG, c = (it - run * NG) * 8;
        int row0, nrow, sb = -1, t0;
        if (run < 256) { row0 = run * 32; nrow = 32; t0 = row0 & (SEQ - 1); } else { sb = run - 256; row0 = MP + 8 * sb; nrow = 8; t0 = 0; }
        float w[2][3][8], bs[2][8];
#pragma unroll
        for (int hf = 0; hf < 2; ++hf) {
#pragma unroll
            for (int j = 0; j < 3; ++j) { const f32x4 a = *(const f32x4*)(FW + j * DFF2 + hf * DFF + c), b2 = *(const f32x4*)(FW + j * DFF2 + hf * DFF + c + 4);
                w[hf][j][0] = a[0]; w[hf][j][1] = a[1]; w[hf][j][2] = a[2]; w[hf][j][3] = a[3]; w[hf][j][4] = b2[0]; w[hf][j][5] = b2[1]; w[hf][j][6] = b2[2]; w[hf][j][7] = b2[3]; }
            const f32x4 a = *(const f32x4*)(FB + hf * DFF + c), b2 = *(const f32x4*)(FB + hf * DFF + c + 4);
            bs[hf][0] = a[0]; bs[hf][1] = a[1]; bs[hf][2] = a[2]; bs[hf][3] = a[3]; bs[hf][4] = b2[0]; bs[hf][5] = b2[1]; bs[hf][6] = b2[2]; bs[hf][7] = b2[3];
        }
        float xm2[2][8], xm1[2][8];
#pragma unroll
        for (int hf = 0; hf < 2; ++hf) {
            if (sb >= 0) { const float* s = SF + (size_t)sb * 2 * DFF2 + hf * DFF + c;
                const f32x4 a = *(const f32x4*)s, b2 = *(const f32x4*)(s + 4), a1 = *(const f32x4*)(s + DFF2), b1 = *(const f32x4*)(s + DFF2 + 4);
                xm2[hf][0] = a[0]; xm2[hf][1] = a[1]; xm2[hf][2] = a[2]; xm2[hf][3] = a[3]; xm2[hf][4] = b2[0]; xm2[hf][5] = b2[1]; xm2[hf][6] = b2[2]; xm2[hf][7] = b2[3];
                xm1[hf][0] = a1[0]; xm1[hf][1] = a1[1]; xm1[hf][2] = a1[2]; xm1[hf][3] = a1[3]; xm1[hf][4] = b1[0]; xm1[hf][5] = b1[1]; xm1[hf][6] = b1[2]; xm1[hf][7] = b1[3]; }
            else if (t0 > 0) { unpack8(*(const v4u*)(UP + (size_t)(row0 - 2) * DFF2 + hf * DFF + c), xm2[hf]); unpack8(*(const v4u*)(UP + (size_t)(row0 - 1) * DFF2 + hf * DFF + c), xm1[hf]); }
            else {
#pragma unroll
                for (int e = 0; e < 8; ++e) { xm2[hf][e] = 0.f; xm1[hf][e] = 0.f; } }
        }
        for (int r0 = 0; r0 < nrow; r0 += 4) {
            v4u u[4][2];
#pragma unroll
            for (int i = 0; i < 4; ++i) { u[i][0] = *(const v4u*)(UP + (size_t)(row0 + r0 + i) * DFF2 + c); u[i][1] = *(const v4u*)(UP + (size_t)(row0 + r0 + i) * DFF2 + DFF + c); }
#pragma unroll
            for (int i = 0; i < 4; ++i) {
                float x[2][8], uc[2][8];
                unpack8(u[i][0], x[0]); unpack8(u[i][1], x[1]);
#pragma unroll
                for (int hf = 0; hf < 2; ++hf)
#pragma unroll
                    for (int e = 0; e < 8; ++e) { uc[hf][e] = bs[hf][e] + w[hf][0][e] * xm2[hf][e] + w[hf][1][e] * xm1[hf][e] + w[hf][2][e] * x[hf][e]; xm2[hf][e] = xm1[hf][e]; xm1[hf][e] = x[hf][e]; }
                float a[8];
#pragma unroll
                for (int e = 0; e < 8; ++e) a[e] = uc[0][e] * sigm(uc[0][e]) * uc[1][e];
                v4u o; o.x = pk2(a[0], a[1]); o.y = pk2(a[2], a[3]); o.z = pk2(a[4], a[5]); o.w = pk2(a[6], a[7]);
                *(v4u*)(ACT + (size_t)(row0 + r0 + i) * DFF + c) = o;
            }
        }
    }
}

template <bool COOP>
__global__ void __launch_bounds__(NT, 2) mega(Params P) {
    extern __shared__ __attribute__((aligned(16))) unsigned char lds_raw[];
    LAS unsigned char* lds = (LAS unsigned char*)lds_raw;
    Ctx C0; C0.tid = threadIdx.x; C0.lane = C0.tid & 63; C0.wave = __builtin_amdgcn_readfirstlane(C0.tid >> 6); C0.bid = blockIdx.x; C0.G = gridDim.x;
    C0.gw = C0.bid * 8 + C0.wave; C0.NGW = C0.G * 8;
    const int lo = P.ph_lo, hi = P.ph_hi;
    if (threadIdx.x < 4) ((LAS unsigned*)(lds + MISC_OFF))[threadIdx.x] = 0u;
    __syncthreads();
    XcdBarrier xbar; xbar.bar = nullptr; xbar.x = 0; xbar.st = nullptr;
    if constexpr (COOP) xbar = xcd_barrier_post((unsigned*)P.ws, (volatile LAS unsigned*)(lds + MISC_OFF));
#ifndef MK_ONLY
#define MK_ONLY -1
#endif
#define IN(k) ((MK_ONLY < 0 || MK_ONLY == (k)) && lo <= (k) && (k) < hi)
#define PH_CTX() Ctx C = C0; unsigned char* ws = wsbase(P); (void)ws; asm volatile("" : "+v"(C.tid), "+v"(C.lane), "+s"(C.wave), "+s"(C.gw), "+s"(C.bid))
#ifndef MK_REPMASK
#define MK_REPMASK 0
#endif
#define NREP(k) (((MK_REPMASK >> (k)) & 1) ? 2 : 1)
#ifndef MK_SUBMASK
#define MK_SUBMASK 0
#endif
#define SUBREP(i) for (int sr_ = 0; sr_ < ((((MK_SUBMASK) >> (i)) & 1) ? 2 : 1); ++sr_)
#define SEAM(k) do { if constexpr (COOP) { if (IN(k) && IN((k) + 1)) { if ((k) == 0) cg::this_grid().sync(); else xcd_barrier(xbar); } } } while (0)

    for (int rep_ = 0; rep_ < NREP(0); ++rep_) if (IN(0)) { PH_CTX(); p0_prologue(P, C, lds); __syncthreads(); }
    SEAM(0);
    for (int rep_ = 0; rep_ < NREP(1); ++rep_) if (IN(1)) { PH_CTX();
        { pg8::Gemm g{(const pg8::bf16_t*)(ws + WS_HB), (const pg8::bf16_t*)(ws + WS_WIN), M, NINP, D}; pg8::StaticOrder S; S.init(M, NINP, C.G, C.bid);
          pg8::EpiIn E{(pg8::bf16_t*)(ws + WS_GLU), (pg8::bf16_t*)(ws + WS_PR), P.out + O_CP, P.out + O_CS, P.out + O_SP, P.out + O_SS};
          pg8::gemm_phase<pg8::EpiIn, pg8::StaticOrder, PG8_ALIGN, PG8_SP2>(lds, g, S, E); }
        { pg8::Gemm g{(const pg8::bf16_t*)(ws + WS_MB), (const pg8::bf16_t*)(ws + WS_WKV), 1024, 4096, D}; pg8::StaticOrder S; S.init(1024, 4096, C.G, (C.bid + C.G - 24) % C.G);
          pg8::EpiKV E{P.out + O_MK, P.out + O_MV, (pg8::bf16_t*)(ws + WS_KB), (pg8::bf16_t*)(ws + WS_VT)};
          pg8::gemm_phase<pg8::EpiKV, pg8::StaticOrder, PG8_ALIGN, PG8_SP2>(lds, g, S, E); }
    }
    SEAM(1);
    for (int rep_ = 0; rep_ < NREP(2); ++rep_) if (IN(2)) { PH_CTX();
        SUBREP(0) for (int tk = C.bid; tk < 640; tk += C.G) {
            if (tk < 512) { const int b = tk >> 7, r0 = (tk & 127) * 16; conv_task<16>(P, C, lds, b * SEQ + r0, r0, -1); }
            else { const int sb = tk - 512; conv_task<8>(P, C, lds, MP + 8 * sb, 0, sb); }
        }
        SUBREP(1) for (int tk = C.bid; tk < 1152; tk += C.G) { const int rg = tk >> 2, hg = tk & 3; prep_wave(P, rg * 32 + (C.wave >> 2) * 16, hg * 4 + (C.wave & 3), C.lane); }
    }
    SEAM(2);
    for (int rep_ = 0; rep_ < NREP(3); ++rep_) if (IN(3)) { PH_CTX();
        const float* swkv = inp(P, I_SWKV);
        SUBREP(2) for (int tk = C.bid; tk < 256; tk += C.G) scan_prompt(P, C, lds, tk >> 2, tk & 3);
        SUBREP(3) for (int tk = C.bid; tk < 4096; tk += C.G) scan_sample(P, C, swkv, tk >> 1, tk & 1);
    }
    SEAM(3);
    for (int rep_ = 0; rep_ < NREP(4); ++rep_) if (IN(4)) { PH_CTX(); for (int m = C.gw; m < M; m += C.NGW) post_row(P, m, C.lane); }
    SEAM(4);
    for (int rep_ = 0; rep_ < NREP(5); ++rep_) if (IN(5)) { PH_CTX(); pg8::Gemm g{(const pg8::bf16_t*)(ws + WS_A2), (const pg8::bf16_t*)(ws + WS_WOUT), M, D, D}; pg8::StaticOrder S; S.init(M, D, C.G, C.bid);
        pg8::EpiF32 E{(float*)(ws + WS_MIX), D}; pg8::gemm_phase<pg8::EpiF32, pg8::StaticOrder, PG8_ALIGN, PG8_SP2>(lds, g, S, E); }
    SEAM(5);
    for (int rep_ = 0; rep_ < NREP(6); ++rep_) if (IN(6)) { PH_CTX(); const float* xp = inp(P, I_XP); const float* xs = inp(P, I_XS); const float* g1 = inp(P, I_NMIXPOST); const float* g2 = inp(P, I_NXAPRE);
        for (int m = C.gw; m < M; m += C.NGW) { const float* xr = m < MP ? xp + (size_t)m * D : xs + (size_t)(m - MP) * D;
        rowpass(xr, (const float*)(ws + WS_MIX) + (size_t)m * D, g1, (float*)(ws + WS_X1) + (size_t)m * D, g2, (bf16*)(ws + WS_HB) + (size_t)m * D, C.lane); } }
    SEAM(6);
    for (int rep_ = 0; rep_ < NREP(7); ++rep_) if (IN(7)) { PH_CTX(); pg8::Gemm g{(const pg8::bf16_t*)(ws + WS_HB), (const pg8::bf16_t*)(ws + WS_WQ), M, D, D}; pg8::StaticOrder S; S.init(M, D, C.G, C.bid);
        pg8::EpiBf16S E{(pg8::bf16_t*)(ws + WS_Q), D, 0.06375871479f  , nullptr};
        pg8::gemm_phase<pg8::EpiBf16S, pg8::StaticOrder, PG8_ALIGN, PG8_SP2>(lds, g, S, E); }
    SEAM(7);
    for (int rep_ = 0; rep_ < NREP(8); ++rep_) if (IN(8)) { PH_CTX();
        SUBREP(4) for (int tk = C.bid; tk < 256; tk += C.G) attn_prompt_task(P, C, lds, tk >> 6, (tk >> 4) & 3, tk & 15);
        SUBREP(5) for (int tk = C.bid; tk < 512; tk += C.G) attn_sample_task(P, C, lds, tk >> 2, tk & 3);
    }
    SEAM(8);
    for (int rep_ = 0; rep_ < NREP(9); ++rep_) if (IN(9)) { PH_CTX(); pg8::Gemm g{(const pg8::bf16_t*)(ws + WS_O), (const pg8::bf16_t*)(ws + WS_WO), M, D, D}; pg8::StaticOrder S; S.init(M, D, C.G, C.bid);
        pg8::EpiF32 E{(float*)(ws + WS_MIX), D}; pg8::gemm_phase<pg8::EpiF32, pg8::StaticOrder, PG8_ALIGN, PG8_SP2>(lds, g, S, E); }
    SEAM(9);
    for (int rep_ = 0; rep_ < NREP(10); ++rep_) if (IN(10)) { PH_CTX(); const float* g1 = inp(P, I_NXAPOST); const float* g2 = inp(P, I_NFFNPRE);
        for (int m = C.gw; m < M; m += C.NGW) { float* x1 = (float*)(ws + WS_X1) + (size_t)m * D;
        rowpass(x1, (const float*)(ws + WS_MIX) + (size_t)m * D, g1, x1, g2, (bf16*)(ws + WS_HB) + (size_t)m * D, C.lane); } }
    SEAM(10);
    for (int rep_ = 0; rep_ < NREP(11); ++rep_) if (IN(11)) { PH_CTX(); pg8::Gemm g{(const pg8::bf16_t*)(ws + WS_HB), (const pg8::bf16_t*)(ws + WS_WUP), M, DFF2, D}; pg8::StaticOrder S; S.init(M, DFF2, C.G, C.bid);
        pg8::EpiBf16S E{(pg8::bf16_t*)(ws + WS_UP), DFF2, 1.0f, P.out + O_FP};
        pg8::gemm_phase<pg8::EpiBf16S, pg8::StaticOrder, PG8_ALIGN, PG8_SP2>(lds, g, S, E); }
    SEAM(11);
    for (int rep_ = 0; rep_ < NREP(12); ++rep_) if (IN(12)) { PH_CTX(); ffn_conv_act(P, C); }
    SEAM(12);
    for (int rep_ = 0; rep_ < NREP(13); ++rep_) if (IN(13)) { PH_CTX(); pg8::Gemm g{(const pg8::bf16_t*)(ws + WS_ACT), (const pg8::bf16_t*)(ws + WS_WDN), M, D, DFF}; pg8::StaticOrder S; S.init(M, D, C.G, C.bid);
        pg8::EpiF32 E{(float*)(ws + WS_MIX), D}; pg8::gemm_phase<pg8::EpiF32, pg8::StaticOrder, PG8_ALIGN, PG8_SP2>(lds, g, S, E); }
    SEAM(13);
    for (int rep_ = 0; rep_ < NREP(14); ++rep_) if (IN(14)) { PH_CTX(); const float* g1 = inp(P, I_NFFNPOST);
        for (int m = C.gw; m < M; m += C.NGW) { const float* x2 = (const float*)(ws + WS_X1) + (size_t)m * D;
        float* yo = m < MP ? P.out + O_YP + (size_t)m * D : P.out + O_YS + (size_t)(m - MP) * D;
        rowpass(x2, (const float*)(ws + WS_MIX) + (size_t)m * D, g1, yo, nullptr, nullptr, C.lane); } }
#undef IN
#undef SEAM
}

#ifndef MK_ONE_LAUNCH
#define MK_ONE_LAUNCH 1
#endif
extern "C" void kernel_launch(void* const* d_in, const int* in_sizes, int n_in, void* d_out, int out_size, void* d_ws, size_t ws_size, hipStream_t stream) {
    static int grid = 0;
    if (grid == 0) {
        if (n_in != N_IN || (size_t)out_size != O_END || ws_size < WS_END) { fprintf(stderr, "kernel_launch: unexpected sizes: n_in %d out %d ws %zu (need %zu)\n", n_in, out_size, ws_size, (size_t)WS_END); grid = -1; return; }
        int dev = 0, cus = 0, per_cu = 0;
        (void)hipGetDevice(&dev); (void)hipDeviceGetAttribute(&cus, hipDeviceAttributeMultiprocessorCount, dev);
        (void)hipFuncSetAttribute((const void*)mega<(MK_ONE_LAUNCH != 0)>, hipFuncAttributeMaxDynamicSharedMemorySize, LDS_BYTES);
        (void)hipOccupancyMaxActiveBlocksPerMultiprocessor(&per_cu, (const void*)mega<(MK_ONE_LAUNCH != 0)>, NT, LDS_BYTES);
        fprintf(stderr, "kernel_launch: cus %d, occupancy query %d block(s)/CU, ws %zu MiB\n", cus, per_cu, ws_size >> 20);
        (void)hipGetLastError();
        grid = cus;
        if (per_cu < 1) { fprintf(stderr, "kernel_launch: occupancy query says 0 blocks per CU\n"); }
    }
    if (grid < 0) return;
    if (hipMemsetAsync(d_ws, 0, 16384, stream) != hipSuccess) { fprintf(stderr, "kernel_launch: hipMemsetAsync failed\n"); return; }
    Params p{};
    for (int i = 0; i < N_IN; ++i) p.in[i] = (const float*)d_in[i];
    p.out = (float*)d_out; p.ws = (unsigned char*)d_ws;
#if MK_ONE_LAUNCH
    p.ph_lo = 0; p.ph_hi = NPHASE;
    void* args[] = {&p};
    hipError_t e = hipLaunchCooperativeKernel((const void*)mega<true>, dim3(grid), dim3(NT), args, LDS_BYTES, stream);
    if (e != hipSuccess) fprintf(stderr, "cooperative launch failed: %s (grid %d)\n", hipGetErrorString(e), grid);
#else
    for (int ph = 0; ph < NPHASE; ++ph) { p.ph_lo = ph; p.ph_hi = ph + 1; hipLaunchKernelGGL((mega<false>), dim3(grid), dim3(NT), LDS_BYTES, stream, p); }
#endif
}
```

Measured before the change: 2.365 ms.

## Store RWKV scan inputs as bf16 and hoist LoRA activations across heads in prep

```diff
diff --git a/kernel.hip b/kernel.hip
--- a/kernel.hip
+++ b/kernel.hip
@@ -303,7 +303,8 @@
 constexpr size_t WS_HB = 130 * MiB, WS_MB = 166 * MiB, WS_A2 = 170 * MiB, WS_MIX = 206 * MiB, WS_X1 = 278 * MiB, WS_Q = 350 * MiB, WS_O = 386 * MiB;
 constexpr size_t WS_KB = 422 * MiB, WS_VT = 426 * MiB, WS_Y = 430 * MiB, WS_G = 466 * MiB, WS_BON = 502 * MiB;
 constexpr size_t WS_SHB = 818 * MiB;
-constexpr size_t WS_SI = 503 * MiB, SI_STRIDE = 36 * MiB;
+constexpr size_t WS_SI = 503 * MiB, SB_STRIDE = 18 * MiB;
+constexpr size_t WS_SW = WS_SI + 5 * SB_STRIDE;
 constexpr size_t WS_UP = 503 * MiB;
 constexpr size_t WS_GLU = 719 * MiB, WS_PR = 737 * MiB;
 constexpr size_t WS_ACT = 719 * MiB;
@@ -405,9 +406,14 @@
 
 constexpr int MISC_OFF = LDS_BYTES - 64;
 struct Ctx { int tid, lane, wave, bid, G, gw, NGW; };
-__device__ __forceinline__ unsigned char* wsbase(const Params& P) { unsigned char* w = P.ws; asm volatile("" : "+s"(w)); return w; }
+__device__ __forceinline__ unsigned char* wsbase(const Params& P) { const unsigned long long x = (unsigned long long)P.ws; int lo = __builtin_amdgcn_readfirstlane((int)(unsigned)x), hi = __builtin_amdgcn_readfirstlane((int)(unsigned)(x >> 32));
+    asm volatile("" : "+s"(lo), "+s"(hi)); return (unsigned char*)(((unsigned long long)(unsigned)hi << 32) | (unsigned)lo); }
 __device__ __forceinline__ const float* inp(const Params& P, int i) { int z; asm volatile("s_mov_b32 %0, 0" : "=s"(z)); return P.in[i + z]; }
 
+#ifndef MK_SUBMASK
+#define MK_SUBMASK 0
+#endif
+#define SUBREP(i) for (int sr_ = 0; sr_ < ((((MK_SUBMASK) >> (i)) & 1) ? 2 : 1); ++sr_)
 template <class ColMap>
 __device__ __forceinline__ void transpose_item(const float* __restrict__ W, int K, int N, bf16* __restrict__ WT, int kb, int jb, int lane, ColMap cm) {
     const int kr = lane >> 4, l16 = lane & 15, k0 = 64 * kb + 16 * kr, j = 64 * jb + 4 * l16;
@@ -451,7 +457,7 @@
     unsigned char* ws = wsbase(P);
     constexpr int I_IN = 32 * 88, I_SQ = 32 * 32, I_UP = 32 * 176, I_DN = 88 * 32;
     constexpr int NITEMS = I_IN + 5 * I_SQ + I_UP + I_DN;
-    for (int it = C.gw; it < NITEMS; it += C.NGW) {
+    SUBREP(6) for (int it = C.gw; it < NITEMS; it += C.NGW) {
         int r = it;
         if (r < I_IN) { transpose_item(inp(P, I_WIN), 2048, 5568, (bf16*)(ws + WS_WIN), r / 88, r % 88, C.lane, MapIn()); continue; } r -= I_IN;
         if (r < I_SQ) { transpose_item(inp(P, I_WK), 2048, 2048, (bf16*)(ws + WS_WKV), r / 32, r % 32, C.lane, MapId()); continue; } r -= I_SQ;
@@ -466,7 +472,7 @@
     { bf16* d = (bf16*)(ws + WS_LW); const float* s = inp(P, I_WLORA); for (int i = gt; i < 1024 * 96; i += ngt) { const int n = i / 96, k = i - n * 96; d[i] = (bf16)f2bf(s[k * 1024 + n]); } }
     { bf16* d = (bf16*)(ws + WS_LA); const float* s = inp(P, I_ALORA); for (int i = gt; i < 1024 * 96; i += ngt) { const int n = i / 96, k = i - n * 96; d[i] = (bf16)f2bf(s[k * 1024 + n]); } }
     { bf16* d = (bf16*)(ws + WS_LG); const float* s = inp(P, I_GLORA); for (int i = gt; i < 1024 * 256; i += ngt) { const int n = i >> 8, k = i & 255; d[i] = (bf16)f2bf(s[k * 1024 + n]); } }
-    for (int m = C.gw; m < M + 1024; m += C.NGW) {
+    SUBREP(7) for (int m = C.gw; m < M + 1024; m += C.NGW) {
         if (m < M) { const float* xr = m < MP ? inp(P, I_XP) + (size_t)m * D : inp(P, I_XS) + (size_t)(m - MP) * D; rms_row_bf16(xr, inp(P, I_NMIXPRE), (bf16*)(ws + WS_HB) + (size_t)m * D, C.lane); }
         else { const int r = m - M; rms_row_bf16(inp(P, I_MEM) + (size_t)r * D, inp(P, I_NMEM), (bf16*)(ws + WS_MB) + (size_t)r * D, C.lane); }
     }
@@ -541,13 +547,13 @@
     __syncthreads();
 }
 
-#define XS8(col_, xs_) do { const v4u cu_ = *(const v4u*)(curp + (col_)); const v4u pu_ = *(const v4u*)(prvp + (col_)); \
-        const f32x4 m0_ = *(const f32x4*)(mup + (col_)), m1_ = *(const f32x4*)(mup + (col_) + 4); float c_, p_; \
+#define XS8(cp_, pp_, mp_, off_, xs_) do { const v4u cu_ = *(const v4u*)((cp_) + (off_)); const v4u pu_ = *(const v4u*)((pp_) + (off_)); \
+        const f32x4 m0_ = *(const f32x4*)((mp_) + (off_)), m1_ = *(const f32x4*)((mp_) + (off_) + 4); float c_, p_; \
         c_ = bflo(cu_.x); p_ = bflo(pu_.x); xs_[0] = c_ + (p_ - c_) * m0_[0]; c_ = bfhi(cu_.x); p_ = bfhi(pu_.x); xs_[1] = c_ + (p_ - c_) * m0_[1]; \
         c_ = bflo(cu_.y); p_ = bflo(pu_.y); xs_[2] = c_ + (p_ - c_) * m0_[2]; c_ = bfhi(cu_.y); p_ = bfhi(pu_.y); xs_[3] = c_ + (p_ - c_) * m0_[3]; \
         c_ = bflo(cu_.z); p_ = bflo(pu_.z); xs_[4] = c_ + (p_ - c_) * m1_[0]; c_ = bfhi(cu_.z); p_ = bfhi(pu_.z); xs_[5] = c_ + (p_ - c_) * m1_[1]; \
         c_ = bflo(cu_.w); p_ = bflo(pu_.w); xs_[6] = c_ + (p_ - c_) * m1_[2]; c_ = bfhi(cu_.w); p_ = bfhi(pu_.w); xs_[7] = c_ + (p_ - c_) * m1_[3]; } while (0)
-#define XS4(col_, xs_) do { const v2u cu_ = *(const v2u*)(curp + (col_)); const v2u pu_ = *(const v2u*)(prvp + (col_)); const f32x4 m0_ = *(const f32x4*)(mup + (col_)); float c_, p_; \
+#define XS4(cp_, pp_, mp_, off_, xs_) do { const v2u cu_ = *(const v2u*)((cp_) + (off_)); const v2u pu_ = *(const v2u*)((pp_) + (off_)); const f32x4 m0_ = *(const f32x4*)((mp_) + (off_)); float c_, p_; \
         c_ = bflo(cu_.x); p_ = bflo(pu_.x); xs_[0] = c_ + (p_ - c_) * m0_[0]; c_ = bfhi(cu_.x); p_ = bfhi(pu_.x); xs_[1] = c_ + (p_ - c_) * m0_[1]; \
         c_ = bflo(cu_.y); p_ = bflo(pu_.y); xs_[2] = c_ + (p_ - c_) * m0_[2]; c_ = bfhi(cu_.y); p_ = bfhi(pu_.y); xs_[3] = c_ + (p_ - c_) * m0_[3]; } while (0)
 __device__ __forceinline__ bf16x8 pack8(const float (&x)[8]) {
@@ -555,7 +561,8 @@
     return __builtin_bit_cast(bf16x8, o);
 }
 __device__ __forceinline__ float tanh_fast(float x) { return 1.0f - 2.0f / (1.0f + __expf(2.0f * x)); }
-__device__ __forceinline__ void prep_wave(const Params& P, int rowbase, int h, int lane) {
+template <int NH>
+__device__ __forceinline__ void prep_wave(const Params& P, int rowbase, int hbase, int lane) {
     const int fr = lane & 15, fq = lane >> 4, row = rowbase + fr;
     unsigned char* ws = wsbase(P);
     const bf16* curp = (const bf16*)(ws + WS_PR) + (size_t)row * NRCP;
@@ -563,78 +570,88 @@
     if (row < MP) { if ((row & (SEQ - 1)) == 0) prvp = (const bf16*)(ws + WS_SHB) + (size_t)NBS * NRCP; }
     else { const int rs = row - MP; if ((rs & 7) == 0) prvp = (const bf16*)(ws + WS_SHB) + (size_t)(rs >> 3) * NRCP; }
     const float* mup = inp(P, I_MU); const float* pkk = inp(P, I_KK); const float* pa0 = inp(P, I_A0); const float* pw0 = inp(P, I_W0); const float* pka = inp(P, I_KA); const float* prk = inp(P, I_RK);
-    const bf16* lw = (const bf16*)(ws + WS_LW); const bf16* la = (const bf16*)(ws + WS_LA); const bf16* lg = (const bf16*)(ws + WS_LG);
+    bf16x8 Aw[3], Aa[3], Ag[8];
+    {   const bf16* c8 = curp + 3072 + 8 * fq; const bf16* p8 = prvp + 3072 + 8 * fq; const float* m8 = mup + 3072 + 8 * fq;
+#pragma unroll
+        for (int s = 0; s < 3; ++s) { float xs[8]; XS8(c8, p8, m8, 32 * s, xs);
+#pragma unroll
+            for (int e = 0; e < 8; ++e) xs[e] = tanh_fast(xs[e]);
+            Aw[s] = pack8(xs); }
+#pragma unroll
+        for (int s = 0; s < 3; ++s) { float xs[8]; XS8(c8, p8, m8, 96 + 32 * s, xs); Aa[s] = pack8(xs); }
+        asm volatile("" ::: "memory");
+#pragma unroll
+        for (int s = 0; s < 8; ++s) { if (s == 4) asm volatile("" ::: "memory");
+            float xs[8]; XS8(c8, p8, m8, 192 + 32 * s, xs);
+#pragma unroll
+            for (int e = 0; e < 8; ++e) xs[e] = sigm(xs[e]);
+            Ag[s] = pack8(xs); }
+        asm volatile("" ::: "memory");
+    }
+    constexpr size_t SS = SB_STRIDE / 2;
     const f32x4 z4 = (f32x4){0.f, 0.f, 0.f, 0.f};
-    f32x4 accW[4] = {z4, z4, z4, z4}, accA[4] = {z4, z4, z4, z4}, accG[4] = {z4, z4, z4, z4};
-    {   bf16x8 A[3];
-#pragma unroll
-        for (int s = 0; s < 3; ++s) { float xs[8]; XS8(3072 + 32 * s + 8 * fq, xs);
-#pragma unroll
-            for (int e = 0; e < 8; ++e) xs[e] = tanh_fast(xs[e]);
-            A[s] = pack8(xs); }
-#pragma unroll
-        for (int nt = 0; nt < 4; ++nt)
-#pragma unroll
-            for (int s = 0; s < 3; ++s) { if (s == 0) asm volatile("" ::: "memory"); const bf16x8 b = *(const bf16x8*)(lw + (size_t)(h * 64 + 16 * nt + fr) * 96 + 32 * s + 8 * fq); accW[nt] = __builtin_amdgcn_mfma_f32_16x16x32_bf16(b, A[s], accW[nt], 0, 0, 0); }
-    }
-    {   bf16x8 A[3];
-#pragma unroll
-        for (int s = 0; s < 3; ++s) { float xs[8]; XS8(3168 + 32 * s + 8 * fq, xs); A[s] = pack8(xs); }
-#pragma unroll
-        for (int nt = 0; nt < 4; ++nt)
-#pragma unroll
-            for (int s = 0; s < 3; ++s) { if (s == 0) asm volatile("" ::: "memory"); const bf16x8 b = *(const bf16x8*)(la + (size_t)(h * 64 + 16 * nt + fr) * 96 + 32 * s + 8 * fq); accA[nt] = __builtin_amdgcn_mfma_f32_16x16x32_bf16(b, A[s], accA[nt], 0, 0, 0); }
-    }
-    {   bf16x8 A[8];
-#pragma unroll
-        for (int s = 0; s < 8; ++s) { float xs[8]; XS8(3264 + 32 * s + 8 * fq, xs);
-#pragma unroll
-            for (int e = 0; e < 8; ++e) xs[e] = sigm(xs[e]);
-            A[s] = pack8(xs); }
-#pragma unroll
-        for (int nt = 0; nt < 4; ++nt)
-#pragma unroll
-            for (int s = 0; s < 8; ++s) { if (s == 0) asm volatile("" ::: "memory"); const bf16x8 b = *(const bf16x8*)(lg + (size_t)(h * 64 + 16 * nt + fr) * 256 + 32 * s + 8 * fq); accG[nt] = __builtin_amdgcn_mfma_f32_16x16x32_bf16(b, A[s], accG[nt], 0, 0, 0); }
-    }
-    float xk[4][4];
-    float ss = 0.f;
-#pragma unroll
-    for (int nt = 0; nt < 4; ++nt) {
-        const int c = h * 64 + 16 * nt + 4 * fq;
-        XS4(1024 + c, xk[nt]);
-        const f32x4 kkw = *(const f32x4*)(pkk + c);
-#pragma unroll
-        for (int e = 0; e < 4; ++e) { const float t = xk[nt][e] * kkw[e]; ss += t * t; }
-    }
-    ss += __shfl_xor(ss, 16); ss += __shfl_xor(ss, 32);
-    const float inv = 1.0f / fmaxf(sqrtf(ss), 1e-12f);
-    float bon = 0.f;
-    float* SI = (float*)(ws + WS_SI); constexpr size_t SS = SI_STRIDE / 4;
-#pragma unroll
-    for (int nt = 0; nt < 4; ++nt) {
-        const int c = h * 64 + 16 * nt + 4 * fq; const size_t o = (size_t)row * RW + c;
-        asm volatile("" ::: "memory");
-        float xr[4], xv[4];
-        XS4(c, xr); XS4(2048 + c, xv);
-        const f32x4 w0 = *(const f32x4*)(pw0 + c), ka = *(const f32x4*)(pka + c), rk = *(const f32x4*)(prk + c);
-        const f32x4 kkw = *(const f32x4*)(pkk + c), a0 = *(const f32x4*)(pa0 + c);
-        f32x4 vr, vw, vk, vv, va, vb;
-#pragma unroll
-        for (int e = 0; e < 4; ++e) {
-            const float ee = 0.6065306597126334f * sigm(w0[e] + accW[nt][e]);
-            vw[e] = __expf(-ee);
-            const float a = sigm(a0[e] + accA[nt][e]);
-            const float kn = xk[nt][e] * kkw[e] * inv;
-            const float k2 = xk[nt][e] * (1.0f + (a - 1.0f) * ka[e]);
-            vr[e] = xr[e]; vk[e] = k2; vv[e] = xv[e]; va[e] = -kn; vb[e] = kn * a;
-            bon += xr[e] * k2 * rk[e];
-        }
-        *(f32x4*)(SI + 0 * SS + o) = vr; *(f32x4*)(SI + 1 * SS + o) = vw; *(f32x4*)(SI + 2 * SS + o) = vk;
-        *(f32x4*)(SI + 3 * SS + o) = vv; *(f32x4*)(SI + 4 * SS + o) = va; *(f32x4*)(SI + 5 * SS + o) = vb;
-        *(f32x4*)((float*)(ws + WS_G) + o) = accG[nt];
-    }
-    bon += __shfl_xor(bon, 16); bon += __shfl_xor(bon, 32);
-    if (fq == 0) ((float*)(ws + WS_BON))[(size_t)row * RH + h] = bon;
+    const int c00 = hbase * 64 + 4 * fq;
+    const bf16* c4 = curp + c00; const bf16* p4 = prvp + c00; const float* m4 = mup + c00;
+    const float* qkk = pkk + c00; const float* qa0 = pa0 + c00; const float* qw0 = pw0 + c00; const float* qka = pka + c00; const float* qrk = prk + c00;
+    const bf16* lw = (const bf16*)(ws + WS_LW) + (size_t)(hbase * 64 + fr) * 96 + 8 * fq; const bf16* la = (const bf16*)(ws + WS_LA) + (size_t)(hbase * 64 + fr) * 96 + 8 * fq;
+    const bf16* lg = (const bf16*)(ws + WS_LG) + (size_t)(hbase * 64 + fr) * 256 + 8 * fq;
+    bf16* sb = (bf16*)(ws + WS_SI) + (size_t)row * RW + c00; float* sw = (float*)(ws + WS_SW) + (size_t)row * RW + c00; bf16* gb = (bf16*)(ws + WS_G) + (size_t)row * RW + c00;
+    float* bonp = (float*)(ws + WS_BON) + (size_t)row * RH + hbase;
+#pragma unroll 1
+    for (int hh = 0; hh < NH; ++hh) {
+        float ss = 0.f;
+#pragma unroll
+        for (int nt = 0; nt < 4; ++nt) {
+            float xk0[4]; XS4(c4, p4, m4, 1024 + 16 * nt, xk0);
+            const f32x4 kkw = *(const f32x4*)(qkk + 16 * nt);
+#pragma unroll
+            for (int e = 0; e < 4; ++e) { const float t = xk0[e] * kkw[e]; ss += t * t; }
+        }
+        ss += __shfl_xor(ss, 16); ss += __shfl_xor(ss, 32);
+        const float inv = 1.0f / fmaxf(sqrtf(ss), 1e-12f);
+        float bon = 0.f;
+#pragma unroll
+        for (int nt = 0; nt < 4; ++nt) {
+            asm volatile("" ::: "memory");
+            f32x4 accW = z4, accA = z4, accG = z4;
+            {   const bf16* lwn = lw + nt * (16 * 96); const bf16* lan = la + nt * (16 * 96); bf16x8 bw[3], ba[3];
+#pragma unroll
+                for (int s = 0; s < 3; ++s) { bw[s] = *(const bf16x8*)(lwn + 32 * s); ba[s] = *(const bf16x8*)(lan + 32 * s); }
+#pragma unroll
+                for (int s = 0; s < 3; ++s) { accW = __builtin_amdgcn_mfma_f32_16x16x32_bf16(bw[s], Aw[s], accW, 0, 0, 0); accA = __builtin_amdgcn_mfma_f32_16x16x32_bf16(ba[s], Aa[s], accA, 0, 0, 0); } }
+            {   const bf16* lgn = lg + nt * (16 * 256); bf16x8 bg[8];
+#pragma unroll
+                for (int s = 0; s < 8; ++s) bg[s] = *(const bf16x8*)(lgn + 32 * s);
+#pragma unroll
+                for (int s = 0; s < 8; ++s) accG = __builtin_amdgcn_mfma_f32_16x16x32_bf16(bg[s], Ag[s], accG, 0, 0, 0); }
+            float xr[4], xv[4], xkk[4];
+            XS4(c4, p4, m4, 16 * nt, xr); XS4(c4, p4, m4, 1024 + 16 * nt, xkk); XS4(c4 + 2048, p4 + 2048, m4 + 2048, 16 * nt, xv);
+            const f32x4 w0 = *(const f32x4*)(qw0 + 16 * nt), ka = *(const f32x4*)(qka + 16 * nt), rk = *(const f32x4*)(qrk + 16 * nt);
+            const f32x4 kkw = *(const f32x4*)(qkk + 16 * nt), a0 = *(const f32x4*)(qa0 + 16 * nt);
+            f32x4 vw; float vk[4], va[4], vb[4];
+#pragma unroll
+            for (int e = 0; e < 4; ++e) {
+                const float ee = 0.6065306597126334f * sigm(w0[e] + accW[e]);
+                vw[e] = __expf(-ee);
+                const float a = sigm(a0[e] + accA[e]);
+                const float kn = xkk[e] * kkw[e] * inv;
+                const float k2 = xkk[e] * (1.0f + (a - 1.0f) * ka[e]);
+                vk[e] = k2; va[e] = -kn; vb[e] = kn * a;
+                bon += xr[e] * k2 * rk[e];
+            }
+            bf16* so = sb + 16 * nt;
+            *(v2u*)(so + 0 * SS) = (v2u){pk2(xr[0], xr[1]), pk2(xr[2], xr[3])};
+            *(v2u*)(so + 1 * SS) = (v2u){pk2(vk[0], vk[1]), pk2(vk[2], vk[3])};
+            *(v2u*)(so + 2 * SS) = (v2u){pk2(xv[0], xv[1]), pk2(xv[2], xv[3])};
+            *(v2u*)(so + 3 * SS) = (v2u){pk2(va[0], va[1]), pk2(va[2], va[3])};
+            *(v2u*)(so + 4 * SS) = (v2u){pk2(vb[0], vb[1]), pk2(vb[2], vb[3])};
+            *(f32x4*)(sw + 16 * nt) = vw;
+            *(v2u*)(gb + 16 * nt) = (v2u){pk2(accG[0], accG[1]), pk2(accG[2], accG[3])};
+        }
+        bon += __shfl_xor(bon, 16); bon += __shfl_xor(bon, 32);
+        if (fq == 0) bonp[hh] = bon;
+        c4 += 64; p4 += 64; m4 += 64; qkk += 64; qa0 += 64; qw0 += 64; qka += 64; qrk += 64; lw += 64 * 96; la += 64 * 96; lg += 64 * 256; sb += 64; sw += 64; gb += 64;
+    }
 }
 
 constexpr int TC = 32, STEPF = 5 * 64 + 16, STEPQ = STEPF / 4, CHUNKQ = TC * STEPQ;
@@ -657,19 +674,26 @@
         yout = allred16(q2[0] + q2[1]); } while (0)
 __device__ __forceinline__ void scan_prompt(const Params& P, const Ctx& C, LAS unsigned char* lds, int chain, int rb) {
     unsigned char* ws = wsbase(P);
-    const float* SI = (const float*)(ws + WS_SI); constexpr size_t SS = SI_STRIDE / 4;
     const int b = chain >> 4, h = chain & 15, m0 = b * SEQ;
     LAS float* buf = (LAS float*)lds;
     constexpr int NCH = SEQ / TC;
     if (C.wave >= 4) {
         const int ht = C.tid - 256;
-        f32x4 stg[11];
-#define SCAN_HLOAD(ck_) do { _Pragma("unroll") for (int q = 0; q < 11; ++q) { const int i4 = ht + q * 256; if (i4 < CHUNKQ) { const int t = i4 / STEPQ, o4 = i4 - t * STEPQ; \
-            const size_t rowo = (size_t)(m0 + (ck_) * TC + t) * RW + h * 64; const float* src; \
-            if (o4 < 80) { const int vec = o4 >> 4; const int arr = vec < 3 ? vec : vec + 1; src = SI + arr * SS + rowo + 4 * (o4 & 15); } \
-            else src = SI + 3 * SS + rowo + rb * 16 + 4 * (o4 - 80); \
-            stg[q] = *(const f32x4*)src; } } } while (0)
-#define SCAN_HWRITE(ck_) do { LAS f32x4* dst = (LAS f32x4*)(buf + ((ck_) & 1) * (TC * STEPF)); _Pragma("unroll") for (int q = 0; q < 11; ++q) { const int i4 = ht + q * 256; if (i4 < CHUNKQ) dst[i4] = stg[q]; } } while (0)
+        const bf16* SB = (const bf16*)(ws + WS_SI); constexpr size_t SBS = SB_STRIDE / 2; const float* SW = (const float*)(ws + WS_SW);
+        v4u stg[7];
+#define SCAN_HLOAD(ck_) do { int htl = ht; asm volatile("" : "+v"(htl)); _Pragma("unroll") for (int q = 0; q < 7; ++q) { const int ip = htl + q * 256; if (ip < TC * 50) { const int t = ip / 50, p = ip - t * 50; \
+            const size_t rowo = (size_t)(m0 + (ck_) * TC + t) * RW + h * 64; const void* src; \
+            if (p < 32) { const int g = p >> 3; const int arr = g == 0 ? 0 : g == 1 ? 1 : g == 2 ? 3 : 4; src = SB + arr * SBS + rowo + 8 * (p & 7); } \
+            else if (p < 34) src = SB + 2 * SBS + rowo + rb * 16 + 8 * (p - 32); \
+            else src = SW + rowo + 4 * (p - 34); \
+            stg[q] = *(const v4u*)src; } } } while (0)
+#define SCAN_HWRITE(ck_) do { int htl = ht; asm volatile("" : "+v"(htl)); LAS float* dbase = buf + ((ck_) & 1) * (TC * STEPF); _Pragma("unroll") for (int q = 0; q < 7; ++q) { const int ip = htl + q * 256; if (ip < TC * 50) { const int t = ip / 50, p = ip - t * 50; \
+            LAS float* d = dbase + t * STEPF; \
+            if (p >= 34) *(LAS v4u*)(d + 64 + 4 * (p - 34)) = stg[q]; \
+            else { const int g = p >> 3; const int off = p < 32 ? (g == 0 ? 0 : g == 1 ? 128 : g == 2 ? 192 : 256) + 8 * (p & 7) : 320 + 8 * (p - 32); \
+                const v4u u = stg[q]; \
+                *(LAS v4u*)(d + off) = (v4u){u.x << 16, u.x & 0xffff0000u, u.y << 16, u.y & 0xffff0000u}; \
+                *(LAS v4u*)(d + off + 4) = (v4u){u.z << 16, u.z & 0xffff0000u, u.w << 16, u.w & 0xffff0000u}; } } } } while (0)
         SCAN_HLOAD(0); SCAN_HWRITE(0); SCAN_HLOAD(1);
         SCAN_BAR();
         for (int ck = 0; ck < NCH; ++ck) {
@@ -706,20 +730,22 @@
     }
     __syncthreads();
 }
+__device__ __forceinline__ f32x4 ld_bf4(const bf16* p) { const v2u u = *(const v2u*)p; return (f32x4){bflo(u.x), bfhi(u.x), bflo(u.y), bfhi(u.y)}; }
 __device__ __forceinline__ void scan_sample(const Params& P, const Ctx& C, const float* swkv, int chain, int half) {
     unsigned char* ws = wsbase(P);
-    const float* SI = (const float*)(ws + WS_SI); constexpr size_t SS = SI_STRIDE / 4;
+    const int b = chain >> 4, h = chain & 15, m0 = MP + 8 * b;
+    const bf16* ub = (const bf16*)(ws + WS_SI) + (size_t)m0 * RW + h * 64; constexpr size_t SBS = SB_STRIDE / 2;
+    const float* uw = (const float*)(ws + WS_SW) + (size_t)m0 * RW + h * 64;
     float* Y = (float*)(ws + WS_Y);
-    const int b = chain >> 4, h = chain & 15, m0 = MP + 8 * b;
-    const int rowl = C.lane >> 4, cl = C.lane & 15, irow = half * 32 + C.wave * 4 + rowl;
+    const int rowl = C.lane >> 4, cl = C.lane & 15, irow = half * 32 + C.wave * 4 + rowl, lo = 4 * cl;
     const f32x4 s4 = *(const f32x4*)(swkv + ((size_t)chain * 64 + irow) * 64 + 4 * cl);
     f32x2 S01 = (f32x2){s4[0], s4[1]}, S23 = (f32x2){s4[2], s4[3]};
     float yk = 0.f;
-#pragma unroll
+#pragma unroll 2
     for (int t = 0; t < 8; ++t) {
-        const size_t rowo = (size_t)(m0 + t) * RW + h * 64;
-        const f32x4 r4 = *(const f32x4*)(SI + 0 * SS + rowo + 4 * cl), w4 = *(const f32x4*)(SI + 1 * SS + rowo + 4 * cl), k4 = *(const f32x4*)(SI + 2 * SS + rowo + 4 * cl);
-        const f32x4 a4 = *(const f32x4*)(SI + 4 * SS + rowo + 4 * cl), b4 = *(const f32x4*)(SI + 5 * SS + rowo + 4 * cl); const float v = SI[3 * SS + rowo + irow];
+        const bf16* ut = ub + t * RW;
+        const f32x4 r4 = ld_bf4(ut + 0 * SBS + lo), k4 = ld_bf4(ut + 1 * SBS + lo), a4 = ld_bf4(ut + 3 * SBS + lo), b4 = ld_bf4(ut + 4 * SBS + lo);
+        const f32x4 w4 = *(const f32x4*)(uw + t * RW + lo); const float v = bflo((unsigned)(ut + 2 * SBS)[irow]);
         float y; SCAN_STEP(S01, S23, r4, w4, k4, a4, b4, v, y);
         yk = (cl == t) ? y : yk;
     }
@@ -730,8 +756,8 @@
 __device__ __forceinline__ void post_row(const Params& P, int row, int lane) {
     unsigned char* ws = wsbase(P);
     const float* Y = (const float*)(ws + WS_Y) + (size_t)row * RW + 16 * lane;
-    const float* V = (const float*)(ws + WS_SI) + 3 * (SI_STRIDE / 4) + (size_t)row * RW + 16 * lane;
-    const float* G = (const float*)(ws + WS_G) + (size_t)row * RW + 16 * lane;
+    const bf16* V = (const bf16*)(ws + WS_SI) + 2 * (SB_STRIDE / 2) + (size_t)row * RW + 16 * lane;
+    const bf16* G = (const bf16*)(ws + WS_G) + (size_t)row * RW + 16 * lane;
     const float bon = ((const float*)(ws + WS_BON))[(size_t)row * RH + (lane >> 2)];
     float y[16], s = 0.f;
 #pragma unroll
@@ -745,7 +771,7 @@
     const float* lg = inp(P, I_LNXG) + 16 * lane; const float* lb = inp(P, I_LNXB) + 16 * lane;
     unsigned o[8];
 #pragma unroll
-    for (int q = 0; q < 4; ++q) { const f32x4 g4 = *(const f32x4*)(lg + 4 * q), b4 = *(const f32x4*)(lb + 4 * q), v4 = *(const f32x4*)(V + 4 * q), gg = *(const f32x4*)(G + 4 * q);
+    for (int q = 0; q < 4; ++q) { const f32x4 g4 = *(const f32x4*)(lg + 4 * q), b4 = *(const f32x4*)(lb + 4 * q), v4 = ld_bf4(V + 4 * q), gg = ld_bf4(G + 4 * q);
         float r[4];
 #pragma unroll
         for (int e = 0; e < 4; ++e) r[e] = (y[4 * q + e] * rstd * g4[e] + b4[e] + bon * v4[e]) * gg[e];
@@ -982,10 +1008,6 @@
 #define MK_REPMASK 0
 #endif
 #define NREP(k) (((MK_REPMASK >> (k)) & 1) ? 2 : 1)
-#ifndef MK_SUBMASK
-#define MK_SUBMASK 0
-#endif
-#define SUBREP(i) for (int sr_ = 0; sr_ < ((((MK_SUBMASK) >> (i)) & 1) ? 2 : 1); ++sr_)
 #define SEAM(k) do { if constexpr (COOP) { if (IN(k) && IN((k) + 1)) { if ((k) == 0) cg::this_grid().sync(); else xcd_barrier(xbar); } } } while (0)
 
     for (int rep_ = 0; rep_ < NREP(0); ++rep_) if (IN(0)) { PH_CTX(); p0_prologue(P, C, lds); __syncthreads(); }
@@ -1004,7 +1026,7 @@
             if (tk < 512) { const int b = tk >> 7, r0 = (tk & 127) * 16; conv_task<16>(P, C, lds, b * SEQ + r0, r0, -1); }
             else { const int sb = tk - 512; conv_task<8>(P, C, lds, MP + 8 * sb, 0, sb); }
         }
-        SUBREP(1) for (int tk = C.bid; tk < 1152; tk += C.G) { const int rg = tk >> 2, hg = tk & 3; prep_wave(P, rg * 32 + (C.wave >> 2) * 16, hg * 4 + (C.wave & 3), C.lane); }
+        SUBREP(1) for (int wt = C.gw; wt < 1152; wt += C.NGW) prep_wave<8>(P, (wt >> 1) * 16, (wt & 1) * 8, C.lane);
     }
     SEAM(2);
     for (int rep_ = 0; rep_ < NREP(3); ++rep_) if (IN(3)) { PH_CTX();
```

After: 2.268 ms. 1.04x faster.
